# Performance work log

Hardware: AMD Instinct MI355X
Metric: run time of the kernel (lower is better)

Reference implementation:

```python
"""Hybrid decoder layer (Hymba-style parallel head groups) with adaLN conditioning.

One layer:
  mod = SiLU(c) @ W_ada + b_ada -> (shift1, scale1, gate1, shift2, scale2, gate2)
  h   = RMSNorm(x) * (1 + scale1) + shift1
  u   = h @ W_in  (single combined projection; columns split among head groups)
    conv group (1024 ch):  y_conv = B * causal_depthwise_conv3(C * H)
    NSA group (8 heads x 128, 2 kv heads): compressed / selected / sliding-window
        branches, each with its own K/V columns, combined by sigmoid gates
  x   = x + gate1 * ([RMSNorm(y_conv) | RMSNorm(y_nsa)] @ W_out)
  h   = RMSNorm(x) * (1 + scale2) + shift2
  x   = x + gate2 * (relu(h @ W1)^2 @ W2)
Output: RMSNorm(x).
Inputs: x (BATCH, SEQ, D_MODEL), c (BATCH, D_MODEL), per-layer weights stacked on a
leading DEPTH axis. Output: (BATCH, SEQ, D_MODEL).
"""
import jax, jax.numpy as jnp
from jax import lax
import numpy as np

D_MODEL = 2048
BATCH = 4
SEQ = 8192
DEPTH = 1

D_MIX = D_MODEL
D_CONV = D_MIX // 2
CONV_WIDTH = 3
N_HEADS = 8
HEAD_DIM = 128
D_ATTN = N_HEADS * HEAD_DIM
N_KV_HEADS = 2
GQA_GROUP = N_HEADS // N_KV_HEADS
D_KV = N_KV_HEADS * HEAD_DIM
N_BRANCH = 3
CMP_LEN = 32
CMP_STRIDE = 16
CMP_HIDDEN = 256
SLC_LEN = 64
N_SLC = 16
WINDOW = 512
Q_BLOCK = 128
ROPE_THETA = 10000.0
D_FF = 4 * D_MODEL
EPS = 1e-6
FORCE_BONUS = 1e4
D_IN = 3 * D_CONV + D_ATTN + 2 * N_BRANCH * D_KV + N_BRANCH * N_HEADS


def rms_norm(x, g):
    xf = x.astype(jnp.float32)
    y = xf * lax.rsqrt(jnp.mean(xf * xf, axis=-1, keepdims=True) + EPS)
    return (y * g.astype(jnp.float32)).astype(x.dtype)


def modulate(h, shift, scale):
    return h * (1 + scale[:, None, :]) + shift[:, None, :]


def rope_tables(seq):
    inv = ROPE_THETA ** (-jnp.arange(0, HEAD_DIM, 2, dtype=jnp.float32) / HEAD_DIM)
    ang = jnp.arange(seq, dtype=jnp.float32)[:, None] * inv[None, :]
    return jnp.cos(ang), jnp.sin(ang)


def apply_rope(x, cos, sin):
    xf = x.astype(jnp.float32)
    x1, x2 = jnp.split(xf, 2, axis=-1)
    c = cos[:, None, :]
    s = sin[:, None, :]
    return jnp.concatenate([x1 * c - x2 * s, x2 * c + x1 * s], axis=-1).astype(x.dtype)


def masked_softmax(s, mask):
    s = jnp.where(mask, s, jnp.finfo(jnp.float32).min)
    p = jax.nn.softmax(s, axis=-1)
    return jnp.where(mask, p, 0.0)


def split_points():
    sizes = [D_CONV, D_CONV, D_CONV, D_ATTN] + [D_KV] * (2 * N_BRANCH) + [N_BRANCH * N_HEADS]
    return [int(v) for v in np.cumsum(sizes)[:-1]]


def short_conv_mixer(u_b, u_c, u_h, conv_w, conv_b):
    v = u_c * u_h
    S = v.shape[1]
    vp = jnp.pad(v, ((0, 0), (CONV_WIDTH - 1, 0), (0, 0)))
    z = conv_b + sum(conv_w[k] * vp[:, k:k + S] for k in range(CONV_WIDTH))
    return u_b * z


def compress(kv, pe, w1, w2):
    S = kv.shape[2]
    n_cmp = (S - CMP_LEN) // CMP_STRIDE + 1
    idx = jnp.arange(n_cmp)[:, None] * CMP_STRIDE + jnp.arange(CMP_LEN)[None, :]
    blocks = kv[:, :, idx, :] + pe
    flat = blocks.reshape(blocks.shape[:3] + (CMP_LEN * HEAD_DIM,))
    return jax.nn.gelu(flat @ w1) @ w2


def nsa_attention(q, k_cmp, v_cmp, k_slc, v_slc, k_win, v_win, gates):
    B, _, S, _ = q.shape
    n_cmp = k_cmp.shape[2]
    n_slc = S // SLC_LEN
    top = min(N_SLC, n_slc)
    n_qb = S // Q_BLOCK
    scale = HEAD_DIM ** -0.5
    cmp_end = jnp.arange(n_cmp) * CMP_STRIDE + CMP_LEN - 1
    ci = jnp.arange(n_cmp)[:, None]
    sj = jnp.arange(n_slc)[None, :]
    cmp_to_slc = ((ci * CMP_STRIDE <= sj * SLC_LEN + SLC_LEN - 1)
                  & (ci * CMP_STRIDE + CMP_LEN - 1 >= sj * SLC_LEN)).astype(jnp.float32)
    k_blocks = k_slc.reshape(B, N_KV_HEADS, n_slc, SLC_LEN, HEAD_DIM)
    v_blocks = v_slc.reshape(B, N_KV_HEADS, n_slc, SLC_LEN, HEAD_DIM)
    pad = ((0, 0), (0, 0), (WINDOW, 0), (0, 0))
    k_wp = jnp.pad(k_win, pad)
    v_wp = jnp.pad(v_win, pad)
    bi = jnp.arange(B)[:, None, None, None]
    gi = jnp.arange(N_KV_HEADS)[None, :, None, None]
    blk_ids = jnp.arange(n_slc)[None, :]
    in_blk = jnp.arange(SLC_LEN)

    def one_block(qb):
        qs = qb * Q_BLOCK
        t = qs + jnp.arange(Q_BLOCK)
        qbk = lax.dynamic_slice_in_dim(q, qs, Q_BLOCK, axis=2).reshape(
            B, N_KV_HEADS, GQA_GROUP, Q_BLOCK, HEAD_DIM)
        s = jnp.einsum('bgrqd,bgnd->bgrqn', qbk, k_cmp).astype(jnp.float32) * scale
        p_cmp = masked_softmax(s, cmp_end[None, :] <= t[:, None])
        o_cmp = jnp.einsum('bgrqn,bgnd->bgrqd', p_cmp.astype(v_cmp.dtype), v_cmp)
        imp = jnp.einsum('bgrqn,nj->bgqj', p_cmp, cmp_to_slc)
        cur = (t // SLC_LEN)[:, None]
        valid = blk_ids * SLC_LEN <= t[:, None]
        forced = (blk_ids == 0) | (blk_ids == cur) | (blk_ids == cur - 1)
        score = jnp.where(valid, imp + jnp.where(forced, FORCE_BONUS, 0.0), -1.0)
        _, sel = lax.top_k(score, top)
        k_sel = k_blocks[bi, gi, sel].reshape(B, N_KV_HEADS, Q_BLOCK, top * SLC_LEN, HEAD_DIM)
        v_sel = v_blocks[bi, gi, sel].reshape(B, N_KV_HEADS, Q_BLOCK, top * SLC_LEN, HEAD_DIM)
        pos = (sel[..., None] * SLC_LEN + in_blk).reshape(B, N_KV_HEADS, Q_BLOCK, top * SLC_LEN)
        s = jnp.einsum('bgrqd,bgqkd->bgrqk', qbk, k_sel).astype(jnp.float32) * scale
        p = masked_softmax(s, (pos <= t[:, None])[:, :, None])
        o_slc = jnp.einsum('bgrqk,bgqkd->bgrqd', p.astype(v_sel.dtype), v_sel)
        kw = lax.dynamic_slice_in_dim(k_wp, qs, WINDOW + Q_BLOCK, axis=2)
        vw = lax.dynamic_slice_in_dim(v_wp, qs, WINDOW + Q_BLOCK, axis=2)
        kpos = (qs - WINDOW + jnp.arange(WINDOW + Q_BLOCK))[None, :]
        wmask = (kpos >= 0) & (kpos <= t[:, None]) & (kpos > t[:, None] - WINDOW)
        s = jnp.einsum('bgrqd,bgkd->bgrqk', qbk, kw).astype(jnp.float32) * scale
        p = masked_softmax(s, wmask)
        o_win = jnp.einsum('bgrqk,bgkd->bgrqd', p.astype(vw.dtype), vw)
        g = lax.dynamic_slice_in_dim(gates, qs, Q_BLOCK, axis=1).reshape(
            B, Q_BLOCK, N_KV_HEADS, GQA_GROUP, N_BRANCH).transpose(0, 2, 3, 1, 4)
        return g[..., 0:1] * o_cmp + g[..., 1:2] * o_slc + g[..., 2:3] * o_win

    out = lax.map(one_block, jnp.arange(n_qb))
    return out.transpose(1, 0, 4, 2, 3, 5).reshape(B, S, D_ATTN)


def setup_inputs(seed: int = 0) -> dict:
    key = jax.random.key(seed)
    ks = jax.random.split(key, 24)
    f32 = jnp.float32

    def nrm(k, shape, s):
        return jax.random.normal(k, shape, f32) * s

    L = DEPTH
    return {
        "x": nrm(ks[0], (BATCH, SEQ, D_MODEL), 1.0),
        "c": nrm(ks[1], (BATCH, D_MODEL), 1.0),
        "w_ada": nrm(ks[2], (L, D_MODEL, 6 * D_MODEL), 0.5 * D_MODEL ** -0.5),
        "b_ada": nrm(ks[3], (L, 6 * D_MODEL), 0.02),
        "norm1_g": 1.0 + nrm(ks[4], (L, D_MODEL), 0.02),
        "w_in": nrm(ks[5], (L, D_MODEL, D_IN), D_MODEL ** -0.5),
        "conv_w": nrm(ks[6], (L, CONV_WIDTH, D_CONV), CONV_WIDTH ** -0.5),
        "conv_b": nrm(ks[7], (L, D_CONV), 0.02),
        "cmp_pe_k": nrm(ks[8], (L, CMP_LEN, HEAD_DIM), 0.1),
        "cmp_pe_v": nrm(ks[9], (L, CMP_LEN, HEAD_DIM), 0.1),
        "cmp_w1_k": nrm(ks[10], (L, CMP_LEN * HEAD_DIM, CMP_HIDDEN), (CMP_LEN * HEAD_DIM) ** -0.5),
        "cmp_w2_k": nrm(ks[11], (L, CMP_HIDDEN, HEAD_DIM), CMP_HIDDEN ** -0.5),
        "cmp_w1_v": nrm(ks[12], (L, CMP_LEN * HEAD_DIM, CMP_HIDDEN), (CMP_LEN * HEAD_DIM) ** -0.5),
        "cmp_w2_v": nrm(ks[13], (L, CMP_HIDDEN, HEAD_DIM), CMP_HIDDEN ** -0.5),
        "gnorm_conv_g": 1.0 + nrm(ks[14], (L, D_CONV), 0.02),
        "gnorm_attn_g": 1.0 + nrm(ks[15], (L, D_ATTN), 0.02),
        "w_out": nrm(ks[16], (L, D_MIX, D_MODEL), D_MIX ** -0.5),
        "norm2_g": 1.0 + nrm(ks[17], (L, D_MODEL), 0.02),
        "w_ff1": nrm(ks[18], (L, D_MODEL, D_FF), D_MODEL ** -0.5),
        "w_ff2": nrm(ks[19], (L, D_FF, D_MODEL), D_FF ** -0.5),
        "normf_g": 1.0 + nrm(ks[20], (D_MODEL,), 0.02),
    }


def reference(x, c, w_ada, b_ada, norm1_g, w_in, conv_w, conv_b, cmp_pe_k, cmp_pe_v,
              cmp_w1_k, cmp_w2_k, cmp_w1_v, cmp_w2_v, gnorm_conv_g, gnorm_attn_g,
              w_out, norm2_g, w_ff1, w_ff2, normf_g):
    B, S, _ = x.shape
    cos, sin = rope_tables(S)
    mod_all = jnp.einsum('bd,ldm->lbm', jax.nn.silu(c), w_ada) + b_ada[:, None, :]
    cuts = split_points()

    def kv_heads(t, rope):
        t = t.reshape(B, S, N_KV_HEADS, HEAD_DIM)
        if rope:
            t = apply_rope(t, cos, sin)
        return t.transpose(0, 2, 1, 3)

    for l in range(DEPTH):
        sh1, sc1, g1, sh2, sc2, g2 = jnp.split(mod_all[l], 6, axis=-1)
        h = modulate(rms_norm(x, norm1_g[l]), sh1, sc1)
        u = h @ w_in[l]
        u_b, u_c, u_h, q, kc, vc, ksl, vsl, kwn, vwn, gl = jnp.split(u, cuts, axis=-1)
        y_conv = short_conv_mixer(u_b, u_c, u_h, conv_w[l], conv_b[l])
        q = apply_rope(q.reshape(B, S, N_HEADS, HEAD_DIM), cos, sin).transpose(0, 2, 1, 3)
        k_cmp = compress(kv_heads(kc, True), cmp_pe_k[l], cmp_w1_k[l], cmp_w2_k[l])
        v_cmp = compress(kv_heads(vc, False), cmp_pe_v[l], cmp_w1_v[l], cmp_w2_v[l])
        gates = jax.nn.sigmoid(gl.astype(jnp.float32)).astype(x.dtype).reshape(
            B, S, N_HEADS, N_BRANCH)
        y_attn = nsa_attention(q, k_cmp, v_cmp, kv_heads(ksl, True), kv_heads(vsl, False),
                               kv_heads(kwn, True), kv_heads(vwn, False), gates)
        mixed = jnp.concatenate([rms_norm(y_conv, gnorm_conv_g[l]),
                                 rms_norm(y_attn, gnorm_attn_g[l])], axis=-1)
        x = x + g1[:, None, :] * (mixed @ w_out[l])
        h = modulate(rms_norm(x, norm2_g[l]), sh2, sc2)
        x = x + g2[:, None, :] * (jnp.square(jax.nn.relu(h @ w_ff1[l])) @ w_ff2[l])
    return rms_norm(x, normf_g)
```

## Files before the change

kernel.hip:

```cpp
#include <hip/hip_runtime.h>
#include <hip/hip_cooperative_groups.h>
#include <cstdint>
#include <cstdio>
namespace cg = cooperative_groups;

#ifndef ONE_LAUNCH
#define ONE_LAUNCH 1
#endif
#ifndef FAST_ATTN
#define FAST_ATTN 1
#endif

#define LAS __attribute__((address_space(3)))
typedef _Float16 h16;
typedef _Float16 half8 __attribute__((ext_vector_type(8)));
typedef _Float16 half4 __attribute__((ext_vector_type(4)));
typedef _Float16 half2v __attribute__((ext_vector_type(2)));
typedef float f32x4 __attribute__((ext_vector_type(4)));
typedef float f32x2 __attribute__((ext_vector_type(2)));
typedef unsigned u32x4 __attribute__((ext_vector_type(4)));
typedef unsigned u32x2 __attribute__((ext_vector_type(2)));

constexpr int NB = 4, SEQ = 8192, NT = NB * SEQ, DM = 2048, DIN = 5656, DINP = 5888, DFF = 8192;
constexpr int OFF_UB = 0, OFF_UC = 1024, OFF_UH = 2048, OFF_Q = 3072, OFF_KC = 4096, OFF_VC = 4352, OFF_KS = 4608, OFF_VS = 4864,
              OFF_KW = 5120, OFF_VW = 5376, OFF_GL = 5632;
constexpr float EPS = 1e-6f;
constexpr int NTHR = 512;
constexpr int LDS_BYTES = 136 * 1024;

constexpr size_t WS_BAR   = 0;
constexpr size_t WS_BAR_BYTES = 16384;
constexpr size_t WS_MOD   = 16384;
constexpr size_t WS_B1P   = WS_MOD + (size_t)4 * 12288 * 4;
constexpr size_t WS_WIN   = WS_B1P + (size_t)2 * 32 * 256 * 4;
constexpr size_t WS_WOUT  = WS_WIN + (size_t)DINP * DM * 2;
constexpr size_t WS_W1    = WS_WOUT + (size_t)DM * DM * 2;
constexpr size_t WS_W2    = WS_W1 + (size_t)DFF * DM * 2;
constexpr size_t WS_CW1K  = WS_W2 + (size_t)DFF * DM * 2;
constexpr size_t WS_CW1V  = WS_CW1K + (size_t)256 * 4096 * 2;
constexpr size_t WS_CW2K  = WS_CW1V + (size_t)256 * 4096 * 2;
constexpr size_t WS_CW2V  = WS_CW2K + (size_t)128 * 256 * 2;
constexpr size_t WS_KCMP  = WS_CW2V + (size_t)128 * 256 * 2;
constexpr size_t WS_VCMP  = WS_KCMP + (size_t)8 * 512 * 128 * 2;
constexpr size_t WS_H     = WS_VCMP + (size_t)8 * 512 * 128 * 2;
constexpr size_t WS_BIG   = WS_H + (size_t)NT * DM * 2;
constexpr size_t WS_U     = WS_BIG;
constexpr size_t WS_YACC  = WS_U + (size_t)NT * DINP * 2;
constexpr size_t WS_HID   = WS_BIG;
constexpr size_t WS_END   = WS_BIG + (size_t)NT * DFF * 2;
static_assert(WS_YACC + (size_t)NT * 1024 * 4 <= WS_END, "ws map");
static_assert(WS_END <= (size_t)1073741824, "ws map fits 4x largest tensor");
static_assert(WS_WIN % 256 == 0 && WS_H % 256 == 0 && WS_BIG % 256 == 0 && WS_YACC % 256 == 0, "alignment");

namespace pg8 {
constexpr int BM = 256, BK = 64, HALF = 128, HTB = HALF * BK * 2, STAGE_BYTES = 8 * HTB, NXCD = 8, WGM = 8;
__host__ __device__ __forceinline__ int lds_byte(int r, int c) { const int st = (r >> 4) * 2 + (c >> 5), rr = r & 15, cc = c & 31, ob = rr * 64 + cc * 2; return st * 1024 + (ob ^ (((ob >> 9) & 1) << 5)); }
__host__ __device__ __forceinline__ void stage_rc(int b, int& R, int& C) { const int st = b / 1024, sb = b % 1024, swz = sb ^ (((sb >> 9) & 1) << 5); R = (st >> 1) * 16 + swz / 64; C = (st & 1) * 32 + (swz % 64) / 2; }
__host__ __device__ __forceinline__ int perm32(int rho) { const int n = rho >> 4, i = rho & 15; return 8 * (i >> 2) + 4 * n + (i & 3); }

struct Unit { int pm, pn; };
struct Gemm { const h16* A; const h16* Bt; int M, N, K; };

struct StaticOrder {
    int nM, nN, nwg, G, c;
    __host__ __device__ void init(int M, int N, int G_, int c_) { nM = M / BM; nN = N / BM; nwg = nM * nN; G = G_; c = c_; }
    __host__ __device__ bool next(int i, Unit& u) const {
        const long L = (long)i * G + c; if (L >= nwg) return false;
        int wgid = (int)L; { const int q = nwg / NXCD, r = nwg % NXCD, xcd = wgid % NXCD, off = wgid / NXCD; wgid = (xcd < r ? xcd * (q + 1) : r * (q + 1) + (xcd - r) * q) + off; }
        const int nig = WGM * nN, gid = wgid / nig, fm = gid * WGM, gsz = (nM - fm) < WGM ? (nM - fm) : WGM;
        u.pm = fm + ((wgid % nig) % gsz); u.pn = (wgid % nig) / gsz; return true;
    }
    __device__ __forceinline__ void a_ready(const Unit&) const {}
    __device__ __forceinline__ void done(const Unit&) const {}
};

__device__ __forceinline__ unsigned pk_h2(float lo, float hi) { half2v v; v.x = (h16)lo; v.y = (h16)hi; return __builtin_bit_cast(unsigned, v); }

template <int ACT> struct EpiF16 {
    static constexpr bool PERM = true, AFTER_DRAIN = false;
    h16* O; int ldc;
    __device__ __forceinline__ void operator()(const f32x4 (&acc)[2][2][4][2], const Unit& u, int wr, int wc, int fr, int fq) const {
        const int row0 = u.pm * BM + wr * 64 + fr; const int col0 = u.pn * BM + wc * 32 + 8 * fq;
#pragma unroll
        for (int ai = 0; ai < 2; ++ai)
#pragma unroll
            for (int m = 0; m < 4; ++m) { h16* rowp = O + (size_t)(row0 + ai * HALF + m * 16) * ldc + col0;
#pragma unroll
                for (int bj = 0; bj < 2; ++bj) { f32x4 v0 = acc[ai][bj][m][0], v1 = acc[ai][bj][m][1];
                    if (ACT == 1) {
#pragma unroll
                        for (int j = 0; j < 4; ++j) { const float a = fmaxf(v0[j], 0.f), b = fmaxf(v1[j], 0.f); v0[j] = a * a; v1[j] = b * b; } }
                    u32x4 w; w.x = pk_h2(v0[0], v0[1]); w.y = pk_h2(v0[2], v0[3]); w.z = pk_h2(v1[0], v1[1]); w.w = pk_h2(v1[2], v1[3]);
                    *(u32x4*)(rowp + bj * HALF) = w; } }
    }
};
struct EpiRes {
    static constexpr bool PERM = false, AFTER_DRAIN = false;
    const float* base; float* out; const float* gate; int gate_ld;
    __device__ __forceinline__ void operator()(const f32x4 (&acc)[2][2][4][2], const Unit& u, int wr, int wc, int fr, int fq) const {
        const int row0 = u.pm * BM + wr * 64 + fr, col0 = u.pn * BM + wc * 32 + 4 * fq; const int b = (u.pm * BM) / SEQ;
        f32x4 gv[2][2];
#pragma unroll
        for (int bj = 0; bj < 2; ++bj)
#pragma unroll
            for (int n = 0; n < 2; ++n) gv[bj][n] = *(const f32x4*)(gate + (size_t)b * gate_ld + col0 + bj * HALF + n * 16);
#pragma unroll
        for (int ai = 0; ai < 2; ++ai)
#pragma unroll
            for (int m = 0; m < 4; ++m) { const size_t ro = (size_t)(row0 + ai * HALF + m * 16) * DM + col0;
#pragma unroll
                for (int bj = 0; bj < 2; ++bj)
#pragma unroll
                    for (int n = 0; n < 2; ++n) { const f32x4 bv = *(const f32x4*)(base + ro + bj * HALF + n * 16);
                        *(f32x4*)(out + ro + bj * HALF + n * 16) = bv + gv[bj][n] * acc[ai][bj][m][n]; } }
    }
};

template <class Epi, class Sched>
__device__ __forceinline__ void gemm_phase(LAS unsigned char* lds, const Gemm g, const Sched& S, const Epi& E) {
    const int tid = threadIdx.x, wid = __builtin_amdgcn_readfirstlane(tid >> 6), lane = tid & 63, wr = wid >> 2, wc = wid & 3, fr = lane & 15, fq = lane >> 4;
    const int K = g.K, nt = K / BK;
    unsigned voffA[2], voffB[2];
#pragma unroll
    for (int i = 0; i < 2; ++i) { int R, C; stage_rc(tid * 16 + i * 8192, R, C); const int Rb = Epi::PERM ? ((R & ~31) + perm32(R & 31)) : R;
        voffA[i] = (unsigned)(R * K + C) * 2u; voffB[i] = (unsigned)(Rb * K + C) * 2u; }
    const size_t kstep = (size_t)(BK * 2);
    const size_t hstep = (size_t)HALF * K * 2;
    const size_t tstep = 2 * hstep;
    const unsigned ldsw = (unsigned)wid * 1024u;
    const int aoff = lds_byte(wr * 64 + fr, fq * 8), boff = lds_byte(wc * 32 + fr, fq * 8);
#define PG8_SA(b, h) (((b) * 2 + (h)) * HTB)
#define PG8_SB(b, h) ((4 + (b) * 2 + (h)) * HTB)
#define PG8_STAGE(bufoff, gbase, voff) do { _Pragma("unroll") for (int _i = 0; _i < 2; ++_i) \
        __builtin_amdgcn_global_load_lds((const unsigned*)((const char*)(gbase) + (voff)[_i]), (LAS unsigned*)(lds + (bufoff) + ldsw + _i * 8192), 16, 0, 0); } while (0)
#define PG8_LDA(dst, b, h) do { _Pragma("unroll") for (int m = 0; m < 4; ++m) _Pragma("unroll") for (int k = 0; k < 2; ++k) dst[m][k] = *(const LAS half8*)(lds + PG8_SA(b, h) + aoff + m * 2048 + k * 1024); } while (0)
#define PG8_LDB(dst, b, h) do { _Pragma("unroll") for (int n = 0; n < 2; ++n) _Pragma("unroll") for (int k = 0; k < 2; ++k) dst[n][k] = *(const LAS half8*)(lds + PG8_SB(b, h) + boff + n * 2048 + k * 1024); } while (0)
#define PG8_MMA(ai, bj, At, Bt) do { __builtin_amdgcn_s_setprio(1); _Pragma("unroll") for (int m = 0; m < 4; ++m) _Pragma("unroll") for (int n = 0; n < 2; ++n) _Pragma("unroll") for (int k = 0; k < 2; ++k) \
        acc[ai][bj][m][n] = __builtin_amdgcn_mfma_f32_16x16x32_f16(Bt[n][k], At[m][k], acc[ai][bj][m][n], 0, 0, 0); __builtin_amdgcn_s_setprio(0); } while (0)
#define PG8_WAIT_V(n) asm volatile("s_waitcnt vmcnt(" #n ")" ::: "memory")
#define PG8_WAIT_L(n) asm volatile("s_waitcnt lgkmcnt(" #n ")" ::: "memory")
#define PG8_BAR __builtin_amdgcn_s_barrier()
#define PG8_SCHED __builtin_amdgcn_sched_barrier(0)
    Unit cur, nxt; int ui = 0;
    if (!S.next(0, cur)) return;
    f32x4 acc[2][2][4][2];
#pragma unroll
    for (int a = 0; a < 2; ++a)
#pragma unroll
        for (int b = 0; b < 2; ++b)
#pragma unroll
            for (int m = 0; m < 4; ++m)
#pragma unroll
                for (int n = 0; n < 2; ++n) acc[a][b][m][n] = (f32x4){0.f, 0.f, 0.f, 0.f};
    half8 At[4][2], B0[2][2], B1[2][2];
    const char* cA = (const char*)g.A + (size_t)cur.pm * tstep; const char* cB = (const char*)g.Bt + (size_t)cur.pn * tstep;
    S.a_ready(cur);
    PG8_STAGE(PG8_SB(0, 0), cB, voffB); PG8_STAGE(PG8_SA(0, 0), cA, voffA); PG8_STAGE(PG8_SB(0, 1), cB + hstep, voffB); PG8_STAGE(PG8_SA(0, 1), cA + hstep, voffA);
    if (wr == 1) PG8_BAR;
    PG8_WAIT_V(4); PG8_BAR;
    PG8_STAGE(PG8_SB(1, 0), cB + kstep, voffB); PG8_STAGE(PG8_SA(1, 0), cA + kstep, voffA); PG8_STAGE(PG8_SB(1, 1), cB + hstep + kstep, voffB);
    PG8_WAIT_V(6); PG8_BAR;
    for (;;) {
        const bool has_next = S.next(ui + 1, nxt);
        const char* nA = has_next ? (const char*)g.A + (size_t)nxt.pm * tstep : cA; const char* nB = has_next ? (const char*)g.Bt + (size_t)nxt.pn * tstep : cB;
        for (int t = 0; t < nt; t += 2) {
            const bool last = (t == nt - 2);
            const char* a1 = cA + (size_t)(t + 1) * kstep;
            const char* a2 = last ? nA : cA + (size_t)(t + 2) * kstep; const char* b2 = last ? nB : cB + (size_t)(t + 2) * kstep;
            const char* a3 = a2 + kstep; const char* b3 = b2 + kstep;
            if (last && has_next) S.a_ready(nxt);
            PG8_LDB(B0, 0, 0); PG8_SCHED; PG8_LDA(At, 0, 0); PG8_STAGE(PG8_SA(1, 1), a1 + hstep, voffA);
            PG8_WAIT_L(8); PG8_BAR; PG8_WAIT_L(0); PG8_MMA(0, 0, At, B0); PG8_BAR; PG8_SCHED;
            PG8_LDB(B1, 0, 1); PG8_STAGE(PG8_SB(0, 0), b2, voffB);
            PG8_BAR; PG8_WAIT_L(0); PG8_MMA(0, 1, At, B1); PG8_BAR;
            PG8_LDA(At, 0, 1); PG8_STAGE(PG8_SA(0, 0), a2, voffA);
            PG8_BAR; PG8_WAIT_L(0); PG8_MMA(1, 0, At, B0); PG8_BAR; PG8_SCHED;
            PG8_STAGE(PG8_SB(0, 1), b2 + hstep, voffB);
            PG8_WAIT_V(6); PG8_BAR; PG8_MMA(1, 1, At, B1); PG8_BAR;
            PG8_LDB(B0, 1, 0); PG8_SCHED; PG8_LDA(At, 1, 0); PG8_STAGE(PG8_SA(0, 1), a2 + hstep, voffA);
            PG8_WAIT_L(8); PG8_BAR; PG8_WAIT_L(0); PG8_MMA(0, 0, At, B0); PG8_BAR; PG8_SCHED;
            PG8_LDB(B1, 1, 1); PG8_STAGE(PG8_SB(1, 0), b3, voffB);
            PG8_BAR; PG8_WAIT_L(0); PG8_MMA(0, 1, At, B1); PG8_BAR;
            PG8_LDA(At, 1, 1); PG8_STAGE(PG8_SA(1, 0), a3, voffA);
            PG8_BAR; PG8_WAIT_L(0); PG8_MMA(1, 0, At, B0); PG8_BAR; PG8_SCHED;
            PG8_STAGE(PG8_SB(1, 1), b3 + hstep, voffB);
            PG8_WAIT_V(6); PG8_BAR; PG8_MMA(1, 1, At, B1); PG8_BAR;
        }
        E(acc, cur, wr, wc, fr, fq); S.done(cur);
        if (!has_next) break;
#pragma unroll
        for (int a = 0; a < 2; ++a)
#pragma unroll
            for (int b = 0; b < 2; ++b)
#pragma unroll
                for (int m = 0; m < 4; ++m)
#pragma unroll
                    for (int n = 0; n < 2; ++n) acc[a][b][m][n] = (f32x4){0.f, 0.f, 0.f, 0.f};
        cur = nxt; cA = nA; cB = nB; ++ui;
    }
    PG8_WAIT_V(0);
    if (wr == 0) PG8_BAR;
    PG8_BAR;
#undef PG8_SA
#undef PG8_SB
#undef PG8_STAGE
#undef PG8_LDA
#undef PG8_LDB
#undef PG8_MMA
#undef PG8_WAIT_V
#undef PG8_WAIT_L
#undef PG8_BAR
#undef PG8_SCHED
}
}

__device__ __forceinline__ float wave_sum(float v) {
#pragma unroll
    for (int o = 1; o < 64; o <<= 1) v += __shfl_xor(v, o);
    return v;
}
__device__ __forceinline__ float wave_max(float v) {
#pragma unroll
    for (int o = 1; o < 64; o <<= 1) v = fmaxf(v, __shfl_xor(v, o));
    return v;
}
__device__ __forceinline__ float bcast_lane(float v, int j) { return __builtin_bit_cast(float, __builtin_amdgcn_readlane(__builtin_bit_cast(int, v), j)); }

struct Ptrs {
    const float* in[21]; float* out; unsigned char* ws;
};

constexpr int P0_ADA = 192, P0_B1 = 64;
constexpr int P0_TWIN = 32 * 23, P0_TWOUT = 32 * 8, P0_TW1 = 32 * 32, P0_TW2 = 128 * 8, P0_TC1 = 64 * 1, P0_TC2 = 4 * 1;
constexpr int P0_OFF_B1 = P0_ADA, P0_OFF_TWIN = P0_OFF_B1 + P0_B1, P0_OFF_TWOUT = P0_OFF_TWIN + P0_TWIN, P0_OFF_TW1 = P0_OFF_TWOUT + P0_TWOUT,
              P0_OFF_TW2 = P0_OFF_TW1 + P0_TW1, P0_OFF_TC1K = P0_OFF_TW2 + P0_TW2, P0_OFF_TC1V = P0_OFF_TC1K + P0_TC1, P0_OFF_TC2K = P0_OFF_TC1V + P0_TC1,
              P0_OFF_TC2V = P0_OFF_TC2K + P0_TC2, P0_ITEMS = P0_OFF_TC2V + P0_TC2;

__device__ __forceinline__ void transpose_tile(const float* __restrict__ W, int K, int N, int Nout, h16* __restrict__ Wt, int item, LAS float* scr, int tid) {
    const int nkt = K / 64; const int kt = item % nkt, ntl = item / nkt;
    { const int c4 = tid & 63, r = tid >> 6; f32x4 v[8];
#pragma unroll
      for (int i = 0; i < 8; ++i) { const int k = kt * 64 + r + 8 * i, n = ntl * 256 + 4 * c4;
          v[i] = (f32x4){0.f, 0.f, 0.f, 0.f}; if (n < N) v[i] = *(const f32x4*)(W + (size_t)k * N + n); }
#pragma unroll
      for (int i = 0; i < 8; ++i) *(LAS f32x4*)(scr + (r + 8 * i) * 260 + 4 * c4) = v[i]; }
    __syncthreads();
    { const int n = tid >> 1, hf = tid & 1;
      if (ntl * 256 + n < Nout) {
#pragma unroll
          for (int q = 0; q < 4; ++q) { half8 o;
#pragma unroll
              for (int j = 0; j < 8; ++j) o[j] = (h16)scr[(32 * hf + 8 * q + j) * 260 + n];
              *(half8*)(Wt + (size_t)(ntl * 256 + n) * K + kt * 64 + 32 * hf + 8 * q) = o; } } }
    __syncthreads();
}

__device__ __forceinline__ void p0_prologue(const Ptrs& P, LAS unsigned char* lds, int G, int bid) {
    const int tid = threadIdx.x;
    LAS float* scr = (LAS float*)lds;
    unsigned char* ws = P.ws;
    for (int it = bid; it < P0_ITEMS; it += G) {
        if (it < P0_ADA) {
            LAS float* sc = scr;
            LAS float* red = scr + 8192;
            const float* c = P.in[1];
            for (int i = tid; i < 8192; i += NTHR) { const float v = c[i]; sc[i] = v / (1.f + __expf(-v)); }
            __syncthreads();
            const int cl = tid & 15, kg = tid >> 4;
            f32x4 a0 = {0, 0, 0, 0}, a1 = a0, a2 = a0, a3 = a0;
            const float* W = P.in[2] + 64 * it + 4 * cl;
#pragma unroll 4
            for (int k = kg; k < 2048; k += 32) { const f32x4 w = *(const f32x4*)(W + (size_t)k * 12288);
                a0 += sc[k] * w; a1 += sc[2048 + k] * w; a2 += sc[4096 + k] * w; a3 += sc[6144 + k] * w; }
#pragma unroll
            for (int j = 0; j < 4; ++j) { red[(kg * 4 + 0) * 64 + 4 * cl + j] = a0[j]; red[(kg * 4 + 1) * 64 + 4 * cl + j] = a1[j];
                red[(kg * 4 + 2) * 64 + 4 * cl + j] = a2[j]; red[(kg * 4 + 3) * 64 + 4 * cl + j] = a3[j]; }
            __syncthreads();
            if (tid < 256) { const int b = tid >> 6, col = tid & 63; float s = 0.f;
                for (int q = 0; q < 32; ++q) s += red[(q * 4 + b) * 64 + col];
                ((float*)(ws + WS_MOD))[b * 12288 + 64 * it + col] = s + P.in[3][64 * it + col]; }
            __syncthreads();
        } else if (it < P0_OFF_TWIN) {
            const int q = it - P0_OFF_B1, kv = q >> 5, part = q & 31;
            const float* pe = P.in[8 + kv]; const float* W1 = P.in[kv ? 12 : 10];
            const int col = tid & 255, kh = tid >> 8; float s = 0.f;
            for (int k = 128 * part + 64 * kh; k < 128 * part + 64 * kh + 64; ++k) s += pe[k] * W1[(size_t)k * 256 + col];
            scr[tid] = s; __syncthreads();
            if (tid < 256) ((float*)(ws + WS_B1P))[(kv * 32 + part) * 256 + tid] = scr[tid] + scr[tid + 256];
            __syncthreads();
        } else if (it < P0_OFF_TWOUT) transpose_tile(P.in[5], DM, DIN, DINP, (h16*)(ws + WS_WIN), it - P0_OFF_TWIN, scr, tid);
        else if (it < P0_OFF_TW1)     transpose_tile(P.in[16], DM, DM, DM, (h16*)(ws + WS_WOUT), it - P0_OFF_TWOUT, scr, tid);
        else if (it < P0_OFF_TW2)     transpose_tile(P.in[18], DM, DFF, DFF, (h16*)(ws + WS_W1), it - P0_OFF_TW1, scr, tid);
        else if (it < P0_OFF_TC1K)    transpose_tile(P.in[19], DFF, DM, DM, (h16*)(ws + WS_W2), it - P0_OFF_TW2, scr, tid);
        else if (it < P0_OFF_TC1V)    transpose_tile(P.in[10], 4096, 256, 256, (h16*)(ws + WS_CW1K), it - P0_OFF_TC1K, scr, tid);
        else if (it < P0_OFF_TC2K)    transpose_tile(P.in[12], 4096, 256, 256, (h16*)(ws + WS_CW1V), it - P0_OFF_TC1V, scr, tid);
        else if (it < P0_OFF_TC2V)    transpose_tile(P.in[11], 256, 128, 128, (h16*)(ws + WS_CW2K), it - P0_OFF_TC2K, scr, tid);
        else                          transpose_tile(P.in[13], 256, 128, 128, (h16*)(ws + WS_CW2V), it - P0_OFF_TC2V, scr, tid);
    }
}

__device__ __forceinline__ void norm_mod_rows(const float* __restrict__ X, const float* __restrict__ gw, const float* __restrict__ mod, int sh_off, int sc_off,
                                              h16* __restrict__ H, int G, int bid) {
    const int lane = threadIdx.x & 63, wave = threadIdx.x >> 6;
    for (int r = bid * 8 + wave; r < NT; r += G * 8) {
        const int b = r >> 13; const float* xr = X + (size_t)r * DM; f32x4 v[8]; float ss = 0.f;
#pragma unroll
        for (int i = 0; i < 8; ++i) { v[i] = *(const f32x4*)(xr + 4 * (lane + 64 * i)); ss += v[i][0] * v[i][0] + v[i][1] * v[i][1] + v[i][2] * v[i][2] + v[i][3] * v[i][3]; }
        ss = wave_sum(ss); const float rstd = rsqrtf(ss * (1.f / DM) + EPS);
        const float* mb = mod + (size_t)b * 12288;
#pragma unroll
        for (int i = 0; i < 8; ++i) { const int c = 4 * (lane + 64 * i);
            const f32x4 g = *(const f32x4*)(gw + c), sh = *(const f32x4*)(mb + sh_off + c), sc = *(const f32x4*)(mb + sc_off + c);
            const f32x4 o = (v[i] * rstd) * g * (1.f + sc) + sh;
            u32x2 w; w.x = pg8::pk_h2(o[0], o[1]); w.y = pg8::pk_h2(o[2], o[3]);
            *(u32x2*)(H + (size_t)r * DM + c) = w; }
    }
}
__device__ __forceinline__ void final_norm_rows(float* __restrict__ X, const float* __restrict__ gw, int G, int bid) {
    const int lane = threadIdx.x & 63, wave = threadIdx.x >> 6;
    for (int r = bid * 8 + wave; r < NT; r += G * 8) {
        float* xr = X + (size_t)r * DM; f32x4 v[8]; float ss = 0.f;
#pragma unroll
        for (int i = 0; i < 8; ++i) { v[i] = *(const f32x4*)(xr + 4 * (lane + 64 * i)); ss += v[i][0] * v[i][0] + v[i][1] * v[i][1] + v[i][2] * v[i][2] + v[i][3] * v[i][3]; }
        ss = wave_sum(ss); const float rstd = rsqrtf(ss * (1.f / DM) + EPS);
#pragma unroll
        for (int i = 0; i < 8; ++i) { const int c = 4 * (lane + 64 * i); const f32x4 g = *(const f32x4*)(gw + c); *(f32x4*)(xr + c) = (v[i] * rstd) * g; }
    }
}

__device__ __forceinline__ void post_u_rows(const Ptrs& P, int G, int bid) {
    const int lane = threadIdx.x & 63, wave = threadIdx.x >> 6;
    h16* U = (h16*)(P.ws + WS_U); h16* MIX = (h16*)(P.ws + WS_H);
    const float* cw = P.in[6]; const float* cb = P.in[7]; const float* gcv = P.in[14];
    const int hsel = lane >> 3, c8 = lane & 7;
    float inv[8];
#pragma unroll
    for (int e = 0; e < 8; ++e) inv[e] = (float)exp2(-(double)(8 * c8 + e) * (13.287712379549449 / 64.0));
    for (int r = bid * 8 + wave; r < NT; r += G * 8) {
        const int pos = r & (SEQ - 1); h16* u = U + (size_t)r * DINP;
        float cs[8], sn[8];
#pragma unroll
        for (int e = 0; e < 8; ++e) { const float ang = (float)pos * inv[e];
            double rev = (double)ang * 0.15915494309189535; rev -= __builtin_rint(rev);
            const float rf = (float)rev; cs[e] = __builtin_amdgcn_cosf(rf); sn[e] = __builtin_amdgcn_sinf(rf); }
#pragma unroll
        for (int rd = 0; rd < 2; ++rd) {
            const int base = rd == 0 ? OFF_Q + 128 * hsel : (hsel < 2 ? OFF_KC + 128 * hsel : (hsel < 4 ? OFF_KS + 128 * (hsel - 2) : OFF_KW + 128 * (hsel - 4)));
            if (rd == 0 || hsel < 6) {
                const half8 x1 = *(const half8*)(u + base + 8 * c8), x2 = *(const half8*)(u + base + 64 + 8 * c8); half8 o1, o2;
#pragma unroll
                for (int e = 0; e < 8; ++e) { const float a = (float)x1[e], bq = (float)x2[e]; o1[e] = (h16)(a * cs[e] - bq * sn[e]); o2[e] = (h16)(bq * cs[e] + a * sn[e]); }
                *(half8*)(u + base + 8 * c8) = o1; *(half8*)(u + base + 64 + 8 * c8) = o2; }
        }
        float y[16]; float ss = 0.f;
#pragma unroll
        for (int hf = 0; hf < 2; ++hf) {
            const int ch = 512 * hf + 8 * lane;
            const half8 ub = *(const half8*)(u + OFF_UB + ch), c0 = *(const half8*)(u + OFF_UC + ch), h0 = *(const half8*)(u + OFF_UH + ch);
            half8 c1 = c0 * (h16)0, h1 = c1, c2 = c1, h2 = c1;
            if (pos >= 1) { c1 = *(const half8*)(u - DINP + OFF_UC + ch); h1 = *(const half8*)(u - DINP + OFF_UH + ch); }
            if (pos >= 2) { c2 = *(const half8*)(u - 2 * DINP + OFF_UC + ch); h2 = *(const half8*)(u - 2 * DINP + OFF_UH + ch); }
#pragma unroll
            for (int j = 0; j < 8; ++j) {
                const float v0 = (float)c0[j] * (float)h0[j], v1 = (float)c1[j] * (float)h1[j], v2 = (float)c2[j] * (float)h2[j];
                const float z = cb[ch + j] + cw[ch + j] * v2 + cw[1024 + ch + j] * v1 + cw[2048 + ch + j] * v0;
                const float yy = (float)ub[j] * z; y[8 * hf + j] = yy; ss += yy * yy; }
        }
        ss = wave_sum(ss); const float rstd = rsqrtf(ss * (1.f / 1024.f) + EPS);
#pragma unroll
        for (int hf = 0; hf < 2; ++hf) { const int ch = 512 * hf + 8 * lane; half8 o;
#pragma unroll
            for (int j = 0; j < 8; ++j) o[j] = (h16)(y[8 * hf + j] * rstd * gcv[ch + j]);
            *(half8*)(MIX + (size_t)r * DM + ch) = o; }
    }
}

__device__ __forceinline__ float gelu_tanh(float x) {
    const float z = 0.7978845608028654f * (x + 0.044715f * x * x * x);
    const float e = __expf(2.f * z);
    const float th = 1.f - 2.f / (e + 1.f);
    return 0.5f * x * (1.f + th);
}
__device__ __forceinline__ void compress_phase(const Ptrs& P, LAS unsigned char* lds, int G, int bid) {
    const int tid = threadIdx.x, lane = tid & 63, w = tid >> 6, fr = lane & 15, fq = lane >> 4;
    const h16* U = (const h16*)(P.ws + WS_U);
    LAS h16* hid = (LAS h16*)lds;
    for (int unit = bid; unit < 256; unit += G) {
        const int kv = unit >> 7, bg = (unit >> 4) & 7, nb = unit & 15, b = bg >> 1, g = bg & 1, n0 = nb * 32;
        const h16* W1t = (const h16*)(P.ws + (kv ? WS_CW1V : WS_CW1K));
        const h16* W2t = (const h16*)(P.ws + (kv ? WS_CW2V : WS_CW2K));
        const float* b1p = (const float*)(P.ws + WS_B1P) + kv * 32 * 256;
        h16* OUT = (h16*)(P.ws + (kv ? WS_VCMP : WS_KCMP)) + (size_t)bg * 512 * 128;
        const int coff = (kv ? OFF_VC : OFF_KC) + g * 128;
        f32x4 acc[2][2];
#pragma unroll
        for (int i = 0; i < 2; ++i)
#pragma unroll
            for (int j = 0; j < 2; ++j) acc[i][j] = (f32x4){0.f, 0.f, 0.f, 0.f};
        half8 fa[2][4][2], fb[2][4][2];
        half8 zero8;
#pragma unroll
        for (int j = 0; j < 8; ++j) zero8[j] = (h16)0.f;
        const h16* arow[2]; bool aok0[2];
#pragma unroll
        for (int mt = 0; mt < 2; ++mt) arow[mt] = U + (size_t)(b * SEQ + 16 * (n0 + 16 * mt + fr)) * DINP + coff + 8 * fq;
        const h16* brow[2];
#pragma unroll
        for (int nt = 0; nt < 2; ++nt) brow[nt] = W1t + (size_t)(32 * w + 16 * nt + fr) * 4096 + 8 * fq;
        (void)aok0;
#define CP_LOAD(buf_, pos_) do { _Pragma("unroll") for (int ks = 0; ks < 4; ++ks) { \
            _Pragma("unroll") for (int mt = 0; mt < 2; ++mt) { const int tok = 16 * (n0 + 16 * mt + fr) + (pos_); \
                fa[buf_][ks][mt] = tok < SEQ ? *(const half8*)(arow[mt] + (size_t)(pos_) * DINP + 32 * ks) : zero8; } \
            _Pragma("unroll") for (int nt = 0; nt < 2; ++nt) fb[buf_][ks][nt] = *(const half8*)(brow[nt] + (pos_) * 128 + 32 * ks); } } while (0)
#define CP_MMA(buf_) do { _Pragma("unroll") for (int ks = 0; ks < 4; ++ks) _Pragma("unroll") for (int mt = 0; mt < 2; ++mt) _Pragma("unroll") for (int nt = 0; nt < 2; ++nt) \
            acc[mt][nt] = __builtin_amdgcn_mfma_f32_16x16x32_f16(fa[buf_][ks][mt], fb[buf_][ks][nt], acc[mt][nt], 0, 0, 0); } while (0)
        CP_LOAD(0, 0);
#pragma unroll 1
        for (int pos = 0; pos < 32; pos += 2) {
            CP_LOAD(1, pos + 1);
            CP_MMA(0);
            if (pos + 2 < 32) CP_LOAD(0, pos + 2);
            CP_MMA(1);
        }
#undef CP_LOAD
#undef CP_MMA
#pragma unroll
        for (int nt = 0; nt < 2; ++nt) { const int col = 32 * w + 16 * nt + fr; float bias = 0.f;
            for (int q = 0; q < 32; ++q) bias += b1p[q * 256 + col];
#pragma unroll
            for (int mt = 0; mt < 2; ++mt)
#pragma unroll
                for (int j = 0; j < 4; ++j) hid[(16 * mt + 4 * fq + j) * 264 + col] = (h16)gelu_tanh(acc[mt][nt][j] + bias); }
        __syncthreads();
        f32x4 acc2[2]; acc2[0] = (f32x4){0.f, 0.f, 0.f, 0.f}; acc2[1] = acc2[0];
#pragma unroll
        for (int ks = 0; ks < 8; ++ks) {
            const half8 bb = *(const half8*)(W2t + (size_t)(16 * w + fr) * 256 + 32 * ks + 8 * fq);
#pragma unroll
            for (int mt = 0; mt < 2; ++mt) { const half8 a = *(const LAS half8*)(hid + (16 * mt + fr) * 264 + 32 * ks + 8 * fq);
                acc2[mt] = __builtin_amdgcn_mfma_f32_16x16x32_f16(a, bb, acc2[mt], 0, 0, 0); }
        }
#pragma unroll
        for (int mt = 0; mt < 2; ++mt)
#pragma unroll
            for (int j = 0; j < 4; ++j) OUT[(size_t)(n0 + 16 * mt + 4 * fq + j) * 128 + 16 * w + fr] = (h16)acc2[mt][j];
        __syncthreads();
    }
}

__device__ __forceinline__ void dot4(const h16* __restrict__ kp, const LAS float* qf, float (&s)[4]) {
    s[0] = s[1] = s[2] = s[3] = 0.f;
#pragma unroll 4
    for (int c = 0; c < 16; ++c) { const half8 kk = *(const half8*)(kp + 8 * c);
#pragma unroll
        for (int j = 0; j < 8; ++j) { const float kf = (float)kk[j];
            s[0] += qf[8 * c + j] * kf; s[1] += qf[128 + 8 * c + j] * kf; s[2] += qf[256 + 8 * c + j] * kf; s[3] += qf[384 + 8 * c + j] * kf; } }
}
__device__ __forceinline__ void attn_simple(const Ptrs& P, LAS unsigned char* lds, int G, int bid) {
    const int lane = threadIdx.x & 63, wave = threadIdx.x >> 6;
    const h16* U = (const h16*)(P.ws + WS_U); float* Y = (float*)(P.ws + WS_YACC);
    LAS float* qf = (LAS float*)lds + wave * 1280;
    LAS float* pbar = qf + 512;
    LAS float* impv = pbar + 512;
    const float scale = 0.08838834764831845f;
    for (int wu = bid * 8 + wave; wu < NB * 2 * SEQ; wu += G * 8) {
        const int b = wu >> 14, g = (wu >> 13) & 1, t = wu & (SEQ - 1);
        const size_t row = (size_t)b * SEQ + t; const h16* urow = U + row * DINP;
#pragma unroll
        for (int hh = 0; hh < 4; ++hh) { const half2v q2 = *(const half2v*)(urow + OFF_Q + (4 * g + hh) * 128 + 2 * lane); qf[hh * 128 + 2 * lane] = (float)q2.x; qf[hh * 128 + 2 * lane + 1] = (float)q2.y; }
        float gt[4][3];
#pragma unroll
        for (int hh = 0; hh < 4; ++hh)
#pragma unroll
            for (int br = 0; br < 3; ++br) { const float x = (float)urow[OFF_GL + (4 * g + hh) * 3 + br]; gt[hh][br] = 1.f / (1.f + __expf(-x)); }
        f32x2 y[4];
#pragma unroll
        for (int hh = 0; hh < 4; ++hh) y[hh] = (f32x2){0.f, 0.f};
        const int nvalid = t >= 31 ? ((t - 31) >> 4) + 1 : 0;
        const h16* KC = (const h16*)(P.ws + WS_KCMP) + (size_t)(b * 2 + g) * 512 * 128;
        const h16* VC = (const h16*)(P.ws + WS_VCMP) + (size_t)(b * 2 + g) * 512 * 128;
        {
            float p[8][4];
#pragma unroll
            for (int c = 0; c < 8; ++c) { const int n = 64 * c + lane; float s[4] = {0.f, 0.f, 0.f, 0.f};
                if (64 * c < nvalid) dot4(KC + (size_t)n * 128, qf, s);
#pragma unroll
                for (int hh = 0; hh < 4; ++hh) p[c][hh] = n < nvalid ? s[hh] * scale : -3.0e38f; }
#pragma unroll
            for (int hh = 0; hh < 4; ++hh) { float m = -3.0e38f;
#pragma unroll
                for (int c = 0; c < 8; ++c) m = fmaxf(m, p[c][hh]);
                m = wave_max(m); float l = 0.f;
#pragma unroll
                for (int c = 0; c < 8; ++c) { const int n = 64 * c + lane; const float e = n < nvalid ? __expf(p[c][hh] - m) : 0.f; p[c][hh] = e; l += e; }
                l = wave_sum(l); const float il = l > 0.f ? 1.f / l : 0.f;
#pragma unroll
                for (int c = 0; c < 8; ++c) p[c][hh] *= il; }
#pragma unroll
            for (int c = 0; c < 8; ++c) pbar[64 * c + lane] = (p[c][0] + p[c][1]) + (p[c][2] + p[c][3]);
            f32x2 o[4];
#pragma unroll
            for (int hh = 0; hh < 4; ++hh) o[hh] = (f32x2){0.f, 0.f};
#pragma unroll
            for (int c = 0; c < 8; ++c) {
                if (64 * c < nvalid) { const int je = (nvalid - 64 * c) < 64 ? (nvalid - 64 * c) : 64;
                    for (int j = 0; j < je; ++j) { const half2v v2 = *(const half2v*)(VC + (size_t)(64 * c + j) * 128 + 2 * lane); const f32x2 vf = {(float)v2.x, (float)v2.y};
#pragma unroll
                        for (int hh = 0; hh < 4; ++hh) o[hh] += bcast_lane(p[c][hh], j) * vf; } } }
#pragma unroll
            for (int hh = 0; hh < 4; ++hh) y[hh] += gt[hh][0] * o[hh];
        }
        unsigned long long sel_lo, sel_hi;
        {
            const int cur = t >> 6;
            float sc2[2];
#pragma unroll
            for (int q = 0; q < 2; ++q) { const int j = lane + 64 * q; float im = 0.f;
#pragma unroll
                for (int d = -1; d <= 3; ++d) { const int n = 4 * j + d; if (n >= 0 && n < 512) im += pbar[n]; }
                const bool valid = 64 * j <= t; const bool forced = (j == 0) || (j == cur) || (j == cur - 1);
                sc2[q] = valid ? im + (forced ? 1.0e4f : 0.f) : -1.f; impv[j] = sc2[q]; }
            int rk0 = 0, rk1 = 0;
            for (int j = 0; j < 128; ++j) { const float v = impv[j];
                rk0 += (v > sc2[0] || (v == sc2[0] && j < lane)) ? 1 : 0;
                rk1 += (v > sc2[1] || (v == sc2[1] && j < lane + 64)) ? 1 : 0; }
            sel_lo = __ballot(rk0 < 16 && 64 * lane <= t);
            sel_hi = __ballot(rk1 < 16 && 64 * (lane + 64) <= t);
        }
#pragma unroll 1
        for (int br = 1; br < 3; ++br) {
            const h16* KB = U + (size_t)b * SEQ * DINP + (br == 1 ? OFF_KS : OFF_KW) + g * 128;
            const h16* VB = U + (size_t)b * SEQ * DINP + (br == 1 ? OFF_VS : OFF_VW) + g * 128;
            float m[4], l[4]; f32x2 o[4];
#pragma unroll
            for (int hh = 0; hh < 4; ++hh) { m[hh] = -1.0e30f; l[hh] = 0.f; o[hh] = (f32x2){0.f, 0.f}; }
            const int nchunk = br == 1 ? 128 : 8; const int wstart = t - 511;
#pragma unroll 1
            for (int ci = 0; ci < nchunk; ++ci) {
                int p0;
                if (br == 1) { const bool on = ci < 64 ? ((sel_lo >> ci) & 1ull) : ((sel_hi >> (ci - 64)) & 1ull); if (!on) continue; p0 = 64 * ci; }
                else { p0 = wstart + 64 * ci; if (p0 + 63 < 0) continue; }
                const int pos = p0 + lane; const bool valid = pos >= 0 && pos <= t;
                float s[4] = {0.f, 0.f, 0.f, 0.f};
                if (valid) dot4(KB + (size_t)pos * DINP, qf, s);
                float pr[4];
#pragma unroll
                for (int hh = 0; hh < 4; ++hh) { const float sv = valid ? s[hh] * scale : -3.0e38f; const float mb = wave_max(sv); const float mn = fmaxf(m[hh], mb);
                    const float al = __expf(m[hh] - mn); const float e = valid ? __expf(sv - mn) : 0.f; pr[hh] = e;
                    l[hh] = l[hh] * al + wave_sum(e); o[hh] *= al; m[hh] = mn; }
                const int j0 = p0 < 0 ? -p0 : 0; const int je = (t - p0) < 63 ? (t - p0) : 63;
                for (int j = j0; j <= je; ++j) { const half2v v2 = *(const half2v*)(VB + (size_t)(p0 + j) * DINP + 2 * lane); const f32x2 vf = {(float)v2.x, (float)v2.y};
#pragma unroll
                    for (int hh = 0; hh < 4; ++hh) o[hh] += bcast_lane(pr[hh], j) * vf; }
            }
#pragma unroll
            for (int hh = 0; hh < 4; ++hh) y[hh] += (gt[hh][br] / l[hh]) * o[hh];
        }
#pragma unroll
        for (int hh = 0; hh < 4; ++hh) *(f32x2*)(Y + row * 1024 + (4 * g + hh) * 128 + 2 * lane) = y[hh];
    }
}


typedef short s16x4 __attribute__((ext_vector_type(4)));
typedef short s16x8 __attribute__((ext_vector_type(8)));
template <bool a0, bool a1> __device__ __forceinline__ void af_qk(const LAS unsigned char* kbuf, const unsigned (&kl)[4], const half8 (&qf)[2][4], f32x4 (&s)[2][4]) {
    const LAS unsigned char* ka[4];
    { int _ln; asm volatile("v_mov_b32 %0, %1" : "=v"(_ln) : "v"(kl[0]));
      const int fr_ = _ln & 15, e_ = (_ln >> 4) ^ fr_;
#pragma unroll
      for (int ks = 0; ks < 4; ++ks) ka[ks] = kbuf + fr_ * 256 + ((e_ ^ (4 * ks)) << 4); }
    half8 kf[2][4];
#pragma unroll
    for (int ks = 0; ks < 4; ++ks) kf[0][ks] = *(const LAS half8*)(ka[ks]);
#pragma unroll
    for (int kt = 0; kt < 4; ++kt) {
        if (kt < 3) {
#pragma unroll
            for (int ks = 0; ks < 4; ++ks) kf[(kt + 1) & 1][ks] = *(const LAS half8*)(ka[ks] + (kt + 1) * 4096); }
        s[0][kt] = (f32x4){0.f, 0.f, 0.f, 0.f}; s[1][kt] = (f32x4){0.f, 0.f, 0.f, 0.f};
#pragma unroll
        for (int ks = 0; ks < 4; ++ks) {
            if (a0) s[0][kt] = __builtin_amdgcn_mfma_f32_16x16x32_f16(kf[kt & 1][ks], qf[0][ks], s[0][kt], 0, 0, 0);
            if (a1) s[1][kt] = __builtin_amdgcn_mfma_f32_16x16x32_f16(kf[kt & 1][ks], qf[1][ks], s[1][kt], 0, 0, 0); }
        __builtin_amdgcn_sched_barrier(0);
    }
}
template <bool a0, bool a1> __device__ __forceinline__ void af_pv(const LAS unsigned char* vbuf, unsigned vl0, int z, const half8 (&pf)[2][2], f32x4 (&o)[2][8]) {
    typedef short v4i16_t __attribute__((ext_vector_type(4)));
    const LAS unsigned char* rb = vbuf + vl0;
    s16x4 vr[2][4];
#define AF_VLOAD(buf_, dt_) do { const LAS unsigned char* _ad = rb + (((dt_) ^ z) << 5); \
        vr[buf_][0] = __builtin_amdgcn_ds_read_tr16_b64_v4i16((LAS v4i16_t*)_ad); vr[buf_][1] = __builtin_amdgcn_ds_read_tr16_b64_v4i16((LAS v4i16_t*)(_ad + 4096)); \
        vr[buf_][2] = __builtin_amdgcn_ds_read_tr16_b64_v4i16((LAS v4i16_t*)(_ad + 8192)); vr[buf_][3] = __builtin_amdgcn_ds_read_tr16_b64_v4i16((LAS v4i16_t*)(_ad + 12288)); } while (0)
    AF_VLOAD(0, 0);
#pragma unroll
    for (int dt = 0; dt < 8; ++dt) {
        if (dt < 7) AF_VLOAD((dt + 1) & 1, dt + 1);
#pragma unroll
        for (int kp = 0; kp < 2; ++kp) {
            const s16x4 lo = vr[dt & 1][2 * kp], hi = vr[dt & 1][2 * kp + 1];
            s16x8 v8; v8[0] = lo[0]; v8[1] = lo[1]; v8[2] = lo[2]; v8[3] = lo[3]; v8[4] = hi[0]; v8[5] = hi[1]; v8[6] = hi[2]; v8[7] = hi[3];
            const half8 vf = __builtin_bit_cast(half8, v8);
            if (a0) o[0][dt] = __builtin_amdgcn_mfma_f32_16x16x32_f16(vf, pf[0][kp], o[0][dt], 0, 0, 0);
            if (a1) o[1][dt] = __builtin_amdgcn_mfma_f32_16x16x32_f16(vf, pf[1][kp], o[1][dt], 0, 0, 0);
        }
        __builtin_amdgcn_sched_barrier(0);
    }
#undef AF_VLOAD
}
__device__ __forceinline__ void af_maskraw(f32x4 (&s)[4], int mbase, int mstep, int fq, int hi, int lo) {
#pragma unroll
    for (int kt = 0; kt < 4; ++kt)
#pragma unroll
        for (int jj = 0; jj < 4; ++jj) { const int met = mbase + mstep * (16 * kt + 4 * fq + jj); s[kt][jj] = (met <= hi && met > lo) ? s[kt][jj] : -3.0e38f; }
}
__device__ __forceinline__ float af_colmax(const f32x4 (&s)[4]) {
    float v = -1.0e30f;
#pragma unroll
    for (int kt = 0; kt < 4; ++kt) v = fmaxf(v, fmaxf(fmaxf(s[kt][0], s[kt][1]), fmaxf(s[kt][2], s[kt][3])));
    v = fmaxf(v, __shfl_xor(v, 16)); v = fmaxf(v, __shfl_xor(v, 32)); return v;
}
__device__ __forceinline__ void af_pack(const f32x4 (&s)[4], half8 (&pf)[2]) {
#pragma unroll
    for (int kp = 0; kp < 2; ++kp) { half8 h;
#pragma unroll
        for (int jj = 0; jj < 4; ++jj) { h[jj] = (h16)s[2 * kp][jj]; h[4 + jj] = (h16)s[2 * kp + 1][jj]; }
        pf[kp] = h; }
}
__device__ __forceinline__ float af_rawmax(const f32x4 (&s)[4]) {
    float v = fmaxf(fmaxf(s[0][0], s[0][1]), fmaxf(s[0][2], s[0][3]));
#pragma unroll
    for (int kt = 1; kt < 4; ++kt) v = fmaxf(v, fmaxf(fmaxf(s[kt][0], s[kt][1]), fmaxf(s[kt][2], s[kt][3])));
    v = fmaxf(v, __shfl_xor(v, 16)); v = fmaxf(v, __shfl_xor(v, 32)); return v;
}
__device__ __forceinline__ void af_online_fast(f32x4 (&s)[4], bool colsel, float& m, float& l, f32x4 (&o)[8], half8 (&pf)[2], float SC) {
    const float mloc = colsel ? af_rawmax(s) * SC : -1.0e30f;
    const float mn = fmaxf(m, mloc); const float al = __builtin_amdgcn_exp2f(m - mn); m = mn;
    const float bias = colsel ? -mn : -1.0e30f; float ps = 0.f;
#pragma unroll
    for (int kt = 0; kt < 4; ++kt)
#pragma unroll
        for (int jj = 0; jj < 4; ++jj) { const float p = __builtin_amdgcn_exp2f(__builtin_fmaf(s[kt][jj], SC, bias)); s[kt][jj] = p; ps += p; }
    l = l * al + ps;
    if (__ballot(al != 1.f) != 0ull) {
#pragma unroll
        for (int dt = 0; dt < 8; ++dt) o[dt] *= al; }
    af_pack(s, pf);
}
__device__ __forceinline__ float af_write(float* Y, size_t row, int colbase, const f32x4 (&o)[8], float sc, bool accumulate) {
    float ss = 0.f;
#pragma unroll
    for (int dt = 0; dt < 8; ++dt) { float* p = Y + row * 1024 + colbase + 16 * dt; f32x4 v = o[dt] * sc; if (accumulate) v += *(const f32x4*)p; *(f32x4*)p = v;
        ss += (v[0] * v[0] + v[1] * v[1]) + (v[2] * v[2] + v[3] * v[3]); }
    return ss;
}
__device__ __forceinline__ float af_sigmoid(float x) { return 1.f / (1.f + __expf(-x)); }

template <bool A0, bool A1>
__device__ __forceinline__ void af_tile_online(const LAS unsigned char* stage, const unsigned (&kl)[4], unsigned vl0, int vz, const half8 (&qf)[2][4], f32x4 (&s)[2][4],
                                               float (&m)[2], float (&l)[2], f32x4 (&o)[2][8], bool needmask, int mbase, int fq, const int (&hi)[2], const int (&lo)[2], float SC) {
    af_qk<A0, A1>(stage, kl, qf, s);
    half8 pf[2][2];
    if (A0) { if (needmask) af_maskraw(s[0], mbase, 1, fq, hi[0], lo[0]); af_online_fast(s[0], hi[0] >= 0, m[0], l[0], o[0], pf[0], SC); } else { pf[0][0] = qf[0][0]; pf[0][1] = qf[0][0]; }
    if (A1) { if (needmask) af_maskraw(s[1], mbase, 1, fq, hi[1], lo[1]); af_online_fast(s[1], hi[1] >= 0, m[1], l[1], o[1], pf[1], SC); } else { pf[1][0] = qf[1][0]; pf[1][1] = qf[1][0]; }
    af_pv<A0, A1>(stage + 16384, vl0, vz, pf, o);
}
#define AF_ISSUE(st_, kb_, vb_, gs_, r0_, needv_) do { int _ln; asm volatile("v_mov_b32 %0, %1" : "=v"(_ln) : "v"(lane)); \
      _Pragma("unroll") for (int _c = 0; _c < 2; ++_c) { const int _row = 8 * w + 4 * _c + (_ln >> 4); \
      const h16* _kp = (kb_) + (size_t)((r0_) + _row) * (gs_) + (((_ln & 15) ^ (_row & 15)) << 3); \
      __builtin_amdgcn_global_load_lds((const unsigned*)_kp, (LAS unsigned*)(lds + (st_) * 32768 + (2 * w + _c) * 1024), 16, 0, 0); \
      if (needv_) { const h16* _vp = (vb_) + (size_t)((r0_) + _row) * (gs_) + (((_ln & 15) ^ (2 * (_row & 7))) << 3); \
      __builtin_amdgcn_global_load_lds((const unsigned*)_vp, (LAS unsigned*)(lds + (st_) * 32768 + 16384 + (2 * w + _c) * 1024), 16, 0, 0); } } } while (0)
#define AF_WAITV(n) asm volatile("s_waitcnt vmcnt(" #n ")" ::: "memory")
#define AF_BAR() do { __builtin_amdgcn_s_barrier(); asm volatile("" ::: "memory"); } while (0)

__device__ __forceinline__ void attn_fast(const Ptrs& P, LAS unsigned char* lds, int G, int bid) {
    const int tid = threadIdx.x, lane = tid & 63, w = __builtin_amdgcn_readfirstlane(tid >> 6), fr = lane & 15, fq = lane >> 4, qi = fr >> 2, hh = fr & 3;
    LAS float* IMP = (LAS float*)(lds + 98304) + w * (8 * 132);
    LAS unsigned* SELM = (LAS unsigned*)(lds + 132096);
    const h16* U = (const h16*)(P.ws + WS_U); float* Y = (float*)(P.ws + WS_YACC);
    const float SC = 0.08838834764831845f * 1.4426950408889634f;
    const int NEGBIG = -(1 << 30);
    unsigned kl[4]; kl[0] = (unsigned)lane; kl[1] = kl[2] = kl[3] = 0u;
    const int vz = (4 * fq + (fr >> 2)) & 7;
    const unsigned vl0 = (unsigned)((4 * fq + (fr >> 2)) * 256 + 8 * (fr & 1) + 16 * ((fr >> 1) & 1));
    const int nunits = (512 + G - 1) / G;
#pragma unroll 1
    for (int ui = 0; ui < nunits; ++ui) {
        int b, qb;
        if (G == 256) { const int idx = (bid & 1) * 32 + (bid >> 3); b = (bid & 7) >> 1; qb = ui == 0 ? 127 - idx : idx; }
        else { const int u = ui * G + bid; if (u >= 512) break;
               b = u >> 7; qb = (((u & 1) ^ ((u >> 8) & 1)) != 0) ? 127 - ((u >> 1) & 63) : ((u >> 1) & 63); }
#pragma unroll 1
        for (int g = 0; g < 2; ++g) {
            const int bg = 2 * b + g;
            int tq[2]; tq[0] = 64 * qb + 8 * w + qi; tq[1] = tq[0] + 4;
            const h16* Ub = U + (size_t)b * SEQ * DINP;
            half8 qf[2][4];
#pragma unroll
            for (int ct = 0; ct < 2; ++ct)
#pragma unroll
                for (int ks = 0; ks < 4; ++ks) qf[ct][ks] = *(const half8*)(Ub + (size_t)tq[ct] * DINP + OFF_Q + (4 * g + hh) * 128 + 32 * ks + 8 * fq);
            for (int i = lane; i < 8 * 132; i += 64) IMP[i] = 0.f;
            f32x4 s[2][4];
            const h16* KC = (const h16*)(P.ws + WS_KCMP) + (size_t)bg * 512 * 128;
            const h16* VC = (const h16*)(P.ws + WS_VCMP) + (size_t)bg * 512 * 128;
            const int ntc = ((4 * qb + 2) >> 6) + 1;
            float m[2], l[2];
            m[0] = m[1] = -1.0e30f; l[0] = l[1] = 0.f;
            AF_ISSUE(0, KC, VC, 128, 0, false);
            if (ntc > 1) AF_ISSUE(1, KC, VC, 128, 64, false);
#pragma unroll 1
            for (int T = 0; T < ntc; ++T) {
                if (T + 1 < ntc) AF_WAITV(2); else AF_WAITV(0);
                AF_BAR();
                if (T + 2 < ntc) AF_ISSUE((T + 2) % 3, KC, VC, 128, 64 * (T + 2), false);
                af_qk<true, true>(lds + (T % 3) * 32768, kl, qf, s);
#pragma unroll
                for (int ct = 0; ct < 2; ++ct) {
                    if (1024 * T + 1039 > 64 * qb) af_maskraw(s[ct], 1024 * T + 31, 16, fq, tq[ct], NEGBIG);
                    const float mn = fmaxf(m[ct], af_rawmax(s[ct]) * SC); const float al = __builtin_amdgcn_exp2f(m[ct] - mn); m[ct] = mn; float ps = 0.f;
#pragma unroll
                    for (int kt = 0; kt < 4; ++kt)
#pragma unroll
                        for (int jj = 0; jj < 4; ++jj) ps += __builtin_amdgcn_exp2f(__builtin_fmaf(s[ct][kt][jj], SC, -mn));
                    l[ct] = l[ct] * al + ps; }
            }
            float il[2];
#pragma unroll
            for (int ct = 0; ct < 2; ++ct) { float lt = l[ct]; lt += __shfl_xor(lt, 16); lt += __shfl_xor(lt, 32); il[ct] = lt > 0.f ? 1.f / lt : 0.f; }
            f32x4 o[2][8];
#pragma unroll
            for (int ct = 0; ct < 2; ++ct)
#pragma unroll
                for (int dt = 0; dt < 8; ++dt) o[ct][dt] = (f32x4){0.f, 0.f, 0.f, 0.f};
            AF_BAR();
            AF_ISSUE(0, KC, VC, 128, 0, true);
            if (ntc > 1) AF_ISSUE(1, KC, VC, 128, 64, true);
#pragma unroll 1
            for (int T = 0; T < ntc; ++T) {
                if (T + 1 < ntc) AF_WAITV(4); else AF_WAITV(0);
                AF_BAR();
                if (T + 2 < ntc) AF_ISSUE((T + 2) % 3, KC, VC, 128, 64 * (T + 2), true);
                af_qk<true, true>(lds + (T % 3) * 32768, kl, qf, s);
                half8 pf[2][2];
#pragma unroll
                for (int ct = 0; ct < 2; ++ct) {
                    if (1024 * T + 1039 > 64 * qb) af_maskraw(s[ct], 1024 * T + 31, 16, fq, tq[ct], NEGBIG);
#pragma unroll
                    for (int kt = 0; kt < 4; ++kt) {
#pragma unroll
                        for (int jj = 0; jj < 4; ++jj) s[ct][kt][jj] = __builtin_amdgcn_exp2f(__builtin_fmaf(s[ct][kt][jj], SC, -m[ct])) * il[ct];
                        float s4 = (s[ct][kt][0] + s[ct][kt][1]) + (s[ct][kt][2] + s[ct][kt][3]), s3 = s[ct][kt][3];
                        s4 += __shfl_xor(s4, 1); s4 += __shfl_xor(s4, 2); s3 += __shfl_xor(s3, 1); s3 += __shfl_xor(s3, 2);
                        if (hh == 0) { LAS float* ip = IMP + (4 * ct + qi) * 132 + 16 * T + 4 * kt + fq;
                            __hip_atomic_fetch_add(ip, s4, __ATOMIC_RELAXED, __HIP_MEMORY_SCOPE_WORKGROUP);
                            __hip_atomic_fetch_add(ip + 1, s3, __ATOMIC_RELAXED, __HIP_MEMORY_SCOPE_WORKGROUP); }
                    }
                    af_pack(s[ct], pf[ct]); }
                af_pv<true, true>(lds + (T % 3) * 32768 + 16384, vl0, vz, pf, o);
            }
#pragma unroll
            for (int ct = 0; ct < 2; ++ct) { int _ln; asm volatile("v_mov_b32 %0, %1" : "=v"(_ln) : "v"(lane));
                const int fr_ = _ln & 15, fq_ = _ln >> 4, hh_ = fr_ & 3;
                const size_t row = (size_t)b * SEQ + 64 * qb + 8 * w + 4 * ct + (fr_ >> 2);
                const float g0 = af_sigmoid((float)U[row * DINP + OFF_GL + (4 * g + hh_) * 3 + 0]);
                af_write(Y, row, (4 * g + hh_) * 128 + 4 * fq_, o[ct], g0, false); }
            __syncthreads();
#pragma unroll 1
            for (int ql = 0; ql < 8; ++ql) {
                LAS float* rowp = IMP + ql * 132;
                float sc0, sc1;
                { const int j = lane; const bool valid = j <= qb, forced = (j == 0) || (j == qb) || (j == qb - 1); const float v = rowp[j]; sc0 = valid ? v + (forced ? 1.0e4f : 0.f) : -1.f; rowp[j] = sc0; }
                { const int j = lane + 64; const bool valid = j <= qb, forced = (j == 0) || (j == qb) || (j == qb - 1); const float v = rowp[j]; sc1 = valid ? v + (forced ? 1.0e4f : 0.f) : -1.f; rowp[j] = sc1; }
                int r0 = 0, r1 = 0;
                for (int j4 = 0; j4 <= qb; j4 += 4) { const f32x4 v4 = *(const LAS f32x4*)(rowp + j4);
#pragma unroll
                    for (int e = 0; e < 4; ++e) { const int j = j4 + e; const float v = v4[e];
                        r0 += (v > sc0 || (v == sc0 && j < lane)) ? 1 : 0; r1 += (v > sc1 || (v == sc1 && j < lane + 64)) ? 1 : 0; } }
                const unsigned long long blo = __ballot(r0 < 16 && lane <= qb), bhi = __ballot(r1 < 16 && lane + 64 <= qb);
                if (lane == 0) { LAS unsigned* sp = SELM + (8 * w + ql) * 4; sp[0] = (unsigned)blo; sp[1] = (unsigned)(blo >> 32); sp[2] = (unsigned)bhi; sp[3] = (unsigned)(bhi >> 32); }
            }
            __syncthreads();
#pragma unroll 1
            for (int br = 1; br < 3; ++br) {
                const h16* KB = Ub + (br == 1 ? OFF_KS : OFF_KW) + g * 128;
                const h16* VB = Ub + (br == 1 ? OFF_VS : OFF_VW) + g * 128;
                const int j_lo = br == 1 ? 0 : (qb >= 8 ? qb - 8 : 0);
                const int nt = qb - j_lo + 1;
                m[0] = m[1] = -1.0e30f; l[0] = l[1] = 0.f;
#pragma unroll
                for (int ct = 0; ct < 2; ++ct)
#pragma unroll
                    for (int dt = 0; dt < 8; ++dt) o[ct][dt] = (f32x4){0.f, 0.f, 0.f, 0.f};
                AF_ISSUE(0, KB, VB, DINP, 64 * j_lo, true);
                if (nt > 1) AF_ISSUE(1, KB, VB, DINP, 64 * (j_lo + 1), true);
                if (nt > 2) AF_ISSUE(2, KB, VB, DINP, 64 * (j_lo + 2), true);
#pragma unroll 1
                for (int i = 0; i < nt; ++i) {
                    const int j = j_lo + i;
                    if (i + 2 < nt) AF_WAITV(8); else if (i + 1 < nt) AF_WAITV(4); else AF_WAITV(0);
                    AF_BAR();
                    if (i + 3 < nt) AF_ISSUE((i + 3) & 3, KB, VB, DINP, 64 * (j + 3), true);
                    int hi[2], lo[2]; bool act[2];
                    const bool needmask = (j == qb) || (br == 2 && 64 * j <= 64 * qb + 63 - 512);
#pragma unroll
                    for (int ct = 0; ct < 2; ++ct) {
                        if (br == 1) { const unsigned wd = SELM[(8 * w + 4 * ct + qi) * 4 + (j >> 5)]; const bool bit = (wd >> (j & 31)) & 1u;
                            act[ct] = __ballot(bit) != 0ull; hi[ct] = bit ? tq[ct] : -1; lo[ct] = NEGBIG; }
                        else { act[ct] = true; hi[ct] = tq[ct]; lo[ct] = tq[ct] - 512; }
                    }
                    const LAS unsigned char* stg = lds + (i & 3) * 32768;
                    if (act[0] && act[1]) af_tile_online<true, true>(stg, kl, vl0, vz, qf, s, m, l, o, needmask, 64 * j, fq, hi, lo, SC);
                    else if (act[0])      af_tile_online<true, false>(stg, kl, vl0, vz, qf, s, m, l, o, needmask, 64 * j, fq, hi, lo, SC);
                    else if (act[1])      af_tile_online<false, true>(stg, kl, vl0, vz, qf, s, m, l, o, needmask, 64 * j, fq, hi, lo, SC);
                }
#pragma unroll
                for (int ct = 0; ct < 2; ++ct) { int _ln; asm volatile("v_mov_b32 %0, %1" : "=v"(_ln) : "v"(lane));
                    const int fr_ = _ln & 15, fq_ = _ln >> 4, hh_ = fr_ & 3;
                    const size_t row = (size_t)b * SEQ + 64 * qb + 8 * w + 4 * ct + (fr_ >> 2);
                    float lt = l[ct]; lt += __shfl_xor(lt, 16); lt += __shfl_xor(lt, 32);
                    const float gg = af_sigmoid((float)U[row * DINP + OFF_GL + (4 * g + hh_) * 3 + br]);
                    (void)af_write(Y, row, (4 * g + hh_) * 128 + 4 * fq_, o[ct], lt > 0.f ? gg / lt : 0.f, true); }
                AF_BAR();
            }
        }
        {
            h16* MIX = (h16*)(P.ws + WS_H); const float* gw = P.in[15];
            int _ln; asm volatile("v_mov_b32 %0, %1" : "=v"(_ln) : "v"(lane));
            const int fr_ = _ln & 15, fq_ = _ln >> 4, hh_ = fr_ & 3;
#pragma unroll 1
            for (int ct = 0; ct < 2; ++ct) {
                const size_t row = (size_t)b * SEQ + 64 * qb + 8 * w + 4 * ct + (fr_ >> 2);
                float sv = 0.f;
#pragma unroll 1
                for (int g2 = 0; g2 < 2; ++g2)
#pragma unroll
                    for (int dt = 0; dt < 8; ++dt) { const f32x4 v = *(const f32x4*)(Y + row * 1024 + (4 * g2 + hh_) * 128 + 16 * dt + 4 * fq_);
                        sv += (v[0] * v[0] + v[1] * v[1]) + (v[2] * v[2] + v[3] * v[3]); }
                sv += __shfl_xor(sv, 1); sv += __shfl_xor(sv, 2); sv += __shfl_xor(sv, 16); sv += __shfl_xor(sv, 32);
                const float rstd = rsqrtf(sv * (1.f / 1024.f) + EPS);
#pragma unroll 1
                for (int g2 = 0; g2 < 2; ++g2)
#pragma unroll
                    for (int dt = 0; dt < 8; ++dt) { const int ch = (4 * g2 + hh_) * 128 + 16 * dt + 4 * fq_;
                        const f32x4 v = *(const f32x4*)(Y + row * 1024 + ch); const f32x4 gv = *(const f32x4*)(gw + ch); const f32x4 ov = v * rstd * gv;
                        u32x2 wv; wv.x = pg8::pk_h2(ov[0], ov[1]); wv.y = pg8::pk_h2(ov[2], ov[3]);
                        *(u32x2*)(MIX + row * DM + 1024 + ch) = wv; }
            }
        }
    }
}

__device__ __forceinline__ void attn_norm_rows(const Ptrs& P, int G, int bid) {
    const int lane = threadIdx.x & 63, wave = threadIdx.x >> 6;
    const float* Y = (const float*)(P.ws + WS_YACC); h16* MIX = (h16*)(P.ws + WS_H); const float* gw = P.in[15];
    for (int r = bid * 8 + wave; r < NT; r += G * 8) {
        f32x4 v[4]; float ss = 0.f;
#pragma unroll
        for (int i = 0; i < 4; ++i) { v[i] = *(const f32x4*)(Y + (size_t)r * 1024 + 4 * (lane + 64 * i)); ss += v[i][0] * v[i][0] + v[i][1] * v[i][1] + v[i][2] * v[i][2] + v[i][3] * v[i][3]; }
        ss = wave_sum(ss); const float rstd = rsqrtf(ss * (1.f / 1024.f) + EPS);
#pragma unroll
        for (int i = 0; i < 4; ++i) { const int c = 4 * (lane + 64 * i); const f32x4 g = *(const f32x4*)(gw + c); const f32x4 o = v[i] * rstd * g;
            u32x2 w; w.x = pg8::pk_h2(o[0], o[1]); w.y = pg8::pk_h2(o[2], o[3]);
            *(u32x2*)(MIX + (size_t)r * DM + 1024 + c) = w; }
    }
}


#define XB_TMO      128
#define XB_XCNT(j)  (256  + 64 * (j))
#define XB_XSUB(j)  (1280 + 64 * (j))
#define XB_XGEN(j)  (2304 + 64 * (j))
#define XB_TOP      3328
#define XB_TOPGEN   3392
#define XCD_BAR_WORDS 3456
#define XB_SPIN_CAP (1u << 18)
__device__ __forceinline__ unsigned xb_ld(unsigned* p)              { return __hip_atomic_load(p, __ATOMIC_RELAXED, __HIP_MEMORY_SCOPE_AGENT); }
__device__ __forceinline__ unsigned xb_add(unsigned* p, unsigned v) { return __hip_atomic_fetch_add(p, v, __ATOMIC_RELAXED, __HIP_MEMORY_SCOPE_AGENT); }
__device__ __forceinline__ unsigned xb_xcc_id() { return (unsigned)__builtin_amdgcn_s_getreg((3 << 11) | 20) & 0xFu; }
#define XB_SPIN(cond, bar) do { unsigned _sp = 0; while (cond) { __builtin_amdgcn_s_sleep(1); \
    if ((++_sp & 255u) == 0u) { if (xb_ld(&(bar)[XB_TMO])) break; if (_sp > XB_SPIN_CAP) { atomicAdd(&(bar)[XB_TMO], 1u); break; } } } } while (0)
struct XcdBarrier { unsigned* bar; unsigned x; volatile LAS unsigned* st; };
__device__ __forceinline__ XcdBarrier xcd_barrier_post(unsigned* bar, volatile LAS unsigned* st) {
    XcdBarrier b; b.bar = bar; b.x = xb_xcc_id(); b.st = st;
    if (threadIdx.x == 0) (void)xb_add(&bar[XB_XCNT(b.x)], 1u);
    return b;
}
__device__ __forceinline__ void xcd_barrier_complete(unsigned* bar, unsigned x, unsigned& nloc, unsigned& nx) {
    const unsigned G = gridDim.x * gridDim.y * gridDim.z;
    unsigned sum, cnt, mine, sp = 0u;
    for (;;) {
        sum = 0u; cnt = 0u; mine = 0u;
#pragma unroll
        for (unsigned j = 0; j < 16; ++j) { const unsigned c = xb_ld(&bar[XB_XCNT(j)]); sum += c; cnt += (c > 0u) ? 1u : 0u; mine = (j == x) ? c : mine; }
        if (sum == G) break;
        __builtin_amdgcn_s_sleep(1);
        if ((++sp & 255u) == 0u) { if (xb_ld(&bar[XB_TMO])) break; if (sp > XB_SPIN_CAP) { atomicAdd(&bar[XB_TMO], 1u); break; } }
    }
    nloc = mine > 0u ? mine : 1u; nx = cnt > 0u ? cnt : 1u;
}
__device__ __forceinline__ void xcd_barrier(const XcdBarrier& b) {
    asm volatile("s_waitcnt vmcnt(0)" ::: "memory");
    __syncthreads();
    if (threadIdx.x == 0) {
        unsigned* bar = b.bar;
        __builtin_amdgcn_s_waitcnt(0);
        unsigned nloc = b.st[0], nx = b.st[1];
        if (nloc == 0u) { xcd_barrier_complete(bar, b.x, nloc, nx); b.st[0] = nloc; b.st[1] = nx; }
        const unsigned old = xb_add(&bar[XB_XSUB(b.x)], 1u);
        const unsigned gen = old / nloc;
        if (old + 1u == (gen + 1u) * nloc) {
            __builtin_amdgcn_fence(__ATOMIC_RELEASE, "agent");
            asm volatile("s_waitcnt vmcnt(0)" ::: "memory");
            const unsigned og = xb_add(&bar[XB_TOP], 1u);
            const unsigned tg = og / nx;
            if (og + 1u == (tg + 1u) * nx) xb_add(&bar[XB_TOPGEN], 1u);
            else XB_SPIN(xb_ld(&bar[XB_TOPGEN]) == tg, bar);
            __builtin_amdgcn_fence(__ATOMIC_ACQUIRE, "agent");
            xb_add(&bar[XB_XGEN(b.x)], 1u);
            asm volatile("s_waitcnt vmcnt(0)" ::: "memory");
        } else {
            XB_SPIN(xb_ld(&bar[XB_XGEN(b.x)]) == gen, bar);
            __builtin_amdgcn_fence(__ATOMIC_ACQUIRE, "agent");
            asm volatile("s_waitcnt vmcnt(0)" ::: "memory");
        }
    }
    __syncthreads();
}

constexpr int NPHASE = 12;
struct Args { Ptrs p; int ph_lo, ph_hi; };

__global__ void __launch_bounds__(NTHR, 2) mega(Args args) {
    extern __shared__ __attribute__((aligned(16))) unsigned char lds_raw[];
    LAS unsigned char* lds = (LAS unsigned char*)lds_raw;
    const Ptrs& P = args.p;
    const int G = gridDim.x, bid = blockIdx.x;
    unsigned char* ws = P.ws;
    const float* mod = (const float*)(ws + WS_MOD);
    const int lo = args.ph_lo, hi = args.ph_hi;
    volatile LAS unsigned* MISC = (volatile LAS unsigned*)(lds + LDS_BYTES - 64);
    if (threadIdx.x < 16) MISC[threadIdx.x] = 0u;
    __syncthreads();
    XcdBarrier xbar; xbar.bar = (unsigned*)(ws + WS_BAR); xbar.x = 0; xbar.st = MISC;
    if (hi - lo > 1) xbar = xcd_barrier_post((unsigned*)(ws + WS_BAR), MISC);
#define PHASE_BEGIN(n) if (lo <= (n) && (n) < hi) {
#define PHASE_END(n) if ((n) + 1 < hi) { if (G != 256) cg::this_grid().sync(); else xcd_barrier(xbar); } }
    PHASE_BEGIN(0) p0_prologue(P, lds, G, bid); PHASE_END(0)
    PHASE_BEGIN(1) norm_mod_rows(P.in[0], P.in[4], mod, 0, 2048, (h16*)(ws + WS_H), G, bid); PHASE_END(1)
    PHASE_BEGIN(2) { pg8::Gemm g{(const h16*)(ws + WS_H), (const h16*)(ws + WS_WIN), NT, DINP, DM}; pg8::StaticOrder S; S.init(NT, DINP, G, bid);
                  pg8::EpiF16<0> E{(h16*)(ws + WS_U), DINP}; pg8::gemm_phase(lds, g, S, E); } PHASE_END(2)
    PHASE_BEGIN(3) post_u_rows(P, G, bid); PHASE_END(3)
    PHASE_BEGIN(4) compress_phase(P, lds, G, bid); PHASE_END(4)
#if FAST_ATTN
    PHASE_BEGIN(5) attn_fast(P, lds, G, bid); PHASE_END(5)
#else
    PHASE_BEGIN(5) PHASE_END(5)
#endif
    PHASE_BEGIN(7) { pg8::Gemm g{(const h16*)(ws + WS_H), (const h16*)(ws + WS_WOUT), NT, DM, DM}; pg8::StaticOrder S; S.init(NT, DM, G, bid);
                  pg8::EpiRes E{P.in[0], P.out, mod + 2 * 2048, 12288}; pg8::gemm_phase(lds, g, S, E); } PHASE_END(7)
    PHASE_BEGIN(8) norm_mod_rows(P.out, P.in[17], mod, 3 * 2048, 4 * 2048, (h16*)(ws + WS_H), G, bid); PHASE_END(8)
    PHASE_BEGIN(9) { pg8::Gemm g{(const h16*)(ws + WS_H), (const h16*)(ws + WS_W1), NT, DFF, DM}; pg8::StaticOrder S; S.init(NT, DFF, G, bid);
                  pg8::EpiF16<1> E{(h16*)(ws + WS_HID), DFF}; pg8::gemm_phase(lds, g, S, E); } PHASE_END(9)
    PHASE_BEGIN(10) { pg8::Gemm g{(const h16*)(ws + WS_HID), (const h16*)(ws + WS_W2), NT, DM, DFF}; pg8::StaticOrder S; S.init(NT, DM, G, bid);
                   pg8::EpiRes E{P.out, P.out, mod + 5 * 2048, 12288}; pg8::gemm_phase(lds, g, S, E); } PHASE_END(10)
    PHASE_BEGIN(11) final_norm_rows(P.out, P.in[20], G, bid); PHASE_END(11)
}

__global__ void __launch_bounds__(NTHR, 2) attn_simple_kernel(Args args) {
    extern __shared__ __attribute__((aligned(16))) unsigned char lds_raw[];
    attn_simple(args.p, (LAS unsigned char*)lds_raw, gridDim.x, blockIdx.x);
}

extern "C" void kernel_launch(void* const* d_in, const int* in_sizes, int n_in, void* d_out, int out_size, void* d_ws, size_t ws_size, hipStream_t stream) {
    static int grid = 0;
    if (grid == 0) {
        if (n_in != 21 || out_size != NT * DM || ws_size < WS_END) { fprintf(stderr, "kernel_launch: unexpected shapes (n_in %d out %d ws %zu need %zu)\n", n_in, out_size, ws_size, (size_t)WS_END); grid = -1; return; }
        int dev = 0, cus = 0, per_cu = 0;
        hipGetDevice(&dev); hipDeviceGetAttribute(&cus, hipDeviceAttributeMultiprocessorCount, dev);
        if (hipFuncSetAttribute((const void*)mega, hipFuncAttributeMaxDynamicSharedMemorySize, LDS_BYTES) != hipSuccess) { fprintf(stderr, "kernel_launch: hipFuncSetAttribute failed\n"); grid = -1; return; }
        if (hipOccupancyMaxActiveBlocksPerMultiprocessor(&per_cu, (const void*)mega, NTHR, LDS_BYTES) != hipSuccess || per_cu < 1) { fprintf(stderr, "kernel_launch: occupancy query says %d\n", per_cu); per_cu = 1; }
        (void)hipGetLastError();
        grid = cus * 1;
        fprintf(stderr, "kernel_launch: cus %d per_cu %d grid %d\n", cus, per_cu, grid);
    }
    if (grid < 0) return;
    if (hipMemsetAsync((char*)d_ws + WS_BAR, 0, WS_BAR_BYTES, stream) != hipSuccess) { fprintf(stderr, "kernel_launch: memset failed\n"); return; }
    Args a{};
    for (int i = 0; i < 21; ++i) a.p.in[i] = (const float*)d_in[i];
    a.p.out = (float*)d_out; a.p.ws = (unsigned char*)d_ws;
#if ONE_LAUNCH == 1
    a.ph_lo = 0; a.ph_hi = NPHASE;
    void* kargs[] = {&a};
    hipError_t e = hipLaunchCooperativeKernel((const void*)mega, dim3(grid), dim3(NTHR), kargs, LDS_BYTES, stream);
    if (e != hipSuccess) fprintf(stderr, "cooperative launch failed: %s (grid %d)\n", hipGetErrorString(e), grid);
#elif ONE_LAUNCH == 3
    {
        void* kargs[] = {&a};
        a.ph_lo = 0; a.ph_hi = 5;
        hipError_t e = hipLaunchCooperativeKernel((const void*)mega, dim3(grid), dim3(NTHR), kargs, LDS_BYTES, stream);
        if (e != hipSuccess) fprintf(stderr, "cooperative launch A failed: %s (grid %d)\n", hipGetErrorString(e), grid);
        hipLaunchKernelGGL(attn_simple_kernel, dim3(grid * 4), dim3(NTHR), 48 * 1024, stream, a);
        a.ph_lo = 6; a.ph_hi = NPHASE;
        e = hipLaunchCooperativeKernel((const void*)mega, dim3(grid), dim3(NTHR), kargs, LDS_BYTES, stream);
        if (e != hipSuccess) fprintf(stderr, "cooperative launch B failed: %s (grid %d)\n", hipGetErrorString(e), grid);
    }
#else
    for (int ph = 0; ph < NPHASE; ++ph) {
        a.ph_lo = ph; a.ph_hi = ph + 1;
        if (ph == 5) hipLaunchKernelGGL(attn_simple_kernel, dim3(grid * 4), dim3(NTHR), 48 * 1024, stream, a);
        else hipLaunchKernelGGL(mega, dim3(grid), dim3(NTHR), LDS_BYTES, stream, a);
    }
#endif
}
```

Before: 4.601 ms.

## Use bf16 for post-attention GEMMs, restage GEMM loop, lazy softmax rescale, batched V loads

The out-projection and FFN GEMMs now read bf16 weights and activations and run bf16 MFMA, with the matching epilogues and norm writers emitting bf16. This is meant to avoid fp16 overflow or range problems in the squared-ReLU hidden and to keep the same MFMA throughput. The GEMM main loop is rescheduled to load both B halves before the MMAs, with fewer waits, and a barrier aligns waves around the epilogue. The attention softmax now rescales only when the running max grows by more than a threshold, and the PV V-loads are issued as batched inline-asm transposed reads with explicit lgkmcnt waits. bf16 gives lower mantissa precision, and the threshold-based rescale changes the numerics slightly.

After: 4.338 ms. 1.06x faster.

```diff
diff --git a/kernel.hip b/kernel.hip
--- a/kernel.hip
+++ b/kernel.hip
@@ -75,8 +75,11 @@
 };
 
 __device__ __forceinline__ unsigned pk_h2(float lo, float hi) { half2v v; v.x = (h16)lo; v.y = (h16)hi; return __builtin_bit_cast(unsigned, v); }
-
-template <int ACT> struct EpiF16 {
+__device__ __forceinline__ unsigned pk_bf2(float lo, float hi) { unsigned r; asm("v_cvt_pk_bf16_f32 %0, %1, %2" : "=v"(r) : "v"(lo), "v"(hi)); return r; }
+template <bool BF> __device__ __forceinline__ unsigned pk2(float lo, float hi) { return BF ? pk_bf2(lo, hi) : pk_h2(lo, hi); }
+typedef short bfx8 __attribute__((ext_vector_type(8)));
+
+template <int ACT, bool BF = false> struct EpiF16 {
     static constexpr bool PERM = true, AFTER_DRAIN = false;
     h16* O; int ldc;
     __device__ __forceinline__ void operator()(const f32x4 (&acc)[2][2][4][2], const Unit& u, int wr, int wc, int fr, int fq) const {
@@ -90,7 +93,7 @@
                     if (ACT == 1) {
 #pragma unroll
                         for (int j = 0; j < 4; ++j) { const float a = fmaxf(v0[j], 0.f), b = fmaxf(v1[j], 0.f); v0[j] = a * a; v1[j] = b * b; } }
-                    u32x4 w; w.x = pk_h2(v0[0], v0[1]); w.y = pk_h2(v0[2], v0[3]); w.z = pk_h2(v1[0], v1[1]); w.w = pk_h2(v1[2], v1[3]);
+                    u32x4 w; w.x = pk2<BF>(v0[0], v0[1]); w.y = pk2<BF>(v0[2], v0[3]); w.z = pk2<BF>(v1[0], v1[1]); w.w = pk2<BF>(v1[2], v1[3]);
                     *(u32x4*)(rowp + bj * HALF) = w; } }
     }
 };
@@ -116,7 +119,7 @@
     }
 };
 
-template <class Epi, class Sched>
+template <bool BF16, class Epi, class Sched, bool ALIGN_EPI = true, bool SP2 = true>
 __device__ __forceinline__ void gemm_phase(LAS unsigned char* lds, const Gemm g, const Sched& S, const Epi& E) {
     const int tid = threadIdx.x, wid = __builtin_amdgcn_readfirstlane(tid >> 6), lane = tid & 63, wr = wid >> 2, wc = wid & 3, fr = lane & 15, fq = lane >> 4;
     const int K = g.K, nt = K / BK;
@@ -136,7 +139,8 @@
 #define PG8_LDA(dst, b, h) do { _Pragma("unroll") for (int m = 0; m < 4; ++m) _Pragma("unroll") for (int k = 0; k < 2; ++k) dst[m][k] = *(const LAS half8*)(lds + PG8_SA(b, h) + aoff + m * 2048 + k * 1024); } while (0)
 #define PG8_LDB(dst, b, h) do { _Pragma("unroll") for (int n = 0; n < 2; ++n) _Pragma("unroll") for (int k = 0; k < 2; ++k) dst[n][k] = *(const LAS half8*)(lds + PG8_SB(b, h) + boff + n * 2048 + k * 1024); } while (0)
 #define PG8_MMA(ai, bj, At, Bt) do { __builtin_amdgcn_s_setprio(1); _Pragma("unroll") for (int m = 0; m < 4; ++m) _Pragma("unroll") for (int n = 0; n < 2; ++n) _Pragma("unroll") for (int k = 0; k < 2; ++k) \
-        acc[ai][bj][m][n] = __builtin_amdgcn_mfma_f32_16x16x32_f16(Bt[n][k], At[m][k], acc[ai][bj][m][n], 0, 0, 0); __builtin_amdgcn_s_setprio(0); } while (0)
+        acc[ai][bj][m][n] = BF16 ? __builtin_amdgcn_mfma_f32_16x16x32_bf16(__builtin_bit_cast(bfx8, Bt[n][k]), __builtin_bit_cast(bfx8, At[m][k]), acc[ai][bj][m][n], 0, 0, 0) \
+                                 : __builtin_amdgcn_mfma_f32_16x16x32_f16(Bt[n][k], At[m][k], acc[ai][bj][m][n], 0, 0, 0); __builtin_amdgcn_s_setprio(0); } while (0)
 #define PG8_WAIT_V(n) asm volatile("s_waitcnt vmcnt(" #n ")" ::: "memory")
 #define PG8_WAIT_L(n) asm volatile("s_waitcnt lgkmcnt(" #n ")" ::: "memory")
 #define PG8_BAR __builtin_amdgcn_s_barrier()
@@ -155,11 +159,19 @@
     half8 At[4][2], B0[2][2], B1[2][2];
     const char* cA = (const char*)g.A + (size_t)cur.pm * tstep; const char* cB = (const char*)g.Bt + (size_t)cur.pn * tstep;
     S.a_ready(cur);
-    PG8_STAGE(PG8_SB(0, 0), cB, voffB); PG8_STAGE(PG8_SA(0, 0), cA, voffA); PG8_STAGE(PG8_SB(0, 1), cB + hstep, voffB); PG8_STAGE(PG8_SA(0, 1), cA + hstep, voffA);
-    if (wr == 1) PG8_BAR;
-    PG8_WAIT_V(4); PG8_BAR;
-    PG8_STAGE(PG8_SB(1, 0), cB + kstep, voffB); PG8_STAGE(PG8_SA(1, 0), cA + kstep, voffA); PG8_STAGE(PG8_SB(1, 1), cB + hstep + kstep, voffB);
-    PG8_WAIT_V(6); PG8_BAR;
+    if constexpr (SP2) {
+        PG8_STAGE(PG8_SB(0, 0), cB, voffB); PG8_STAGE(PG8_SB(0, 1), cB + hstep, voffB); PG8_STAGE(PG8_SA(0, 0), cA, voffA); PG8_STAGE(PG8_SA(0, 1), cA + hstep, voffA);
+        if (wr == 1) PG8_BAR;
+        PG8_WAIT_V(2); PG8_BAR;
+        PG8_STAGE(PG8_SB(1, 0), cB + kstep, voffB); PG8_STAGE(PG8_SA(1, 0), cA + kstep, voffA); PG8_STAGE(PG8_SB(1, 1), cB + hstep + kstep, voffB);
+        PG8_WAIT_V(6); PG8_BAR;
+    } else {
+        PG8_STAGE(PG8_SB(0, 0), cB, voffB); PG8_STAGE(PG8_SA(0, 0), cA, voffA); PG8_STAGE(PG8_SB(0, 1), cB + hstep, voffB); PG8_STAGE(PG8_SA(0, 1), cA + hstep, voffA);
+        if (wr == 1) PG8_BAR;
+        PG8_WAIT_V(4); PG8_BAR;
+        PG8_STAGE(PG8_SB(1, 0), cB + kstep, voffB); PG8_STAGE(PG8_SA(1, 0), cA + kstep, voffA); PG8_STAGE(PG8_SB(1, 1), cB + hstep + kstep, voffB);
+        PG8_WAIT_V(6); PG8_BAR;
+    }
     for (;;) {
         const bool has_next = S.next(ui + 1, nxt);
         const char* nA = has_next ? (const char*)g.A + (size_t)nxt.pm * tstep : cA; const char* nB = has_next ? (const char*)g.Bt + (size_t)nxt.pn * tstep : cB;
@@ -169,6 +181,16 @@
             const char* a2 = last ? nA : cA + (size_t)(t + 2) * kstep; const char* b2 = last ? nB : cB + (size_t)(t + 2) * kstep;
             const char* a3 = a2 + kstep; const char* b3 = b2 + kstep;
             if (last && has_next) S.a_ready(nxt);
+            if constexpr (SP2) {
+            PG8_LDB(B0, 0, 0); PG8_LDB(B1, 0, 1); PG8_SCHED; PG8_LDA(At, 0, 0); PG8_STAGE(PG8_SA(1, 1), a1 + hstep, voffA);
+            PG8_WAIT_V(8); PG8_WAIT_L(0); PG8_BAR; PG8_MMA(0, 0, At, B0); PG8_MMA(0, 1, At, B1); PG8_BAR; PG8_SCHED;
+            PG8_LDA(At, 0, 1); PG8_STAGE(PG8_SB(0, 0), b2, voffB); PG8_STAGE(PG8_SB(0, 1), b2 + hstep, voffB); PG8_STAGE(PG8_SA(0, 0), a2, voffA);
+            PG8_WAIT_V(8); PG8_WAIT_L(0); PG8_BAR; PG8_MMA(1, 0, At, B0); PG8_MMA(1, 1, At, B1); PG8_BAR; PG8_SCHED;
+            PG8_LDB(B0, 1, 0); PG8_LDB(B1, 1, 1); PG8_SCHED; PG8_LDA(At, 1, 0); PG8_STAGE(PG8_SA(0, 1), a2 + hstep, voffA);
+            PG8_WAIT_V(8); PG8_WAIT_L(0); PG8_BAR; PG8_MMA(0, 0, At, B0); PG8_MMA(0, 1, At, B1); PG8_BAR; PG8_SCHED;
+            PG8_LDA(At, 1, 1); PG8_STAGE(PG8_SB(1, 0), b3, voffB); PG8_STAGE(PG8_SB(1, 1), b3 + hstep, voffB); PG8_STAGE(PG8_SA(1, 0), a3, voffA);
+            PG8_WAIT_V(8); PG8_WAIT_L(0); PG8_BAR; PG8_MMA(1, 0, At, B0); PG8_MMA(1, 1, At, B1); PG8_BAR; PG8_SCHED;
+            } else {
             PG8_LDB(B0, 0, 0); PG8_SCHED; PG8_LDA(At, 0, 0); PG8_STAGE(PG8_SA(1, 1), a1 + hstep, voffA);
             PG8_WAIT_L(8); PG8_BAR; PG8_WAIT_L(0); PG8_MMA(0, 0, At, B0); PG8_BAR; PG8_SCHED;
             PG8_LDB(B1, 0, 1); PG8_STAGE(PG8_SB(0, 0), b2, voffB);
@@ -185,7 +207,9 @@
             PG8_BAR; PG8_WAIT_L(0); PG8_MMA(1, 0, At, B0); PG8_BAR; PG8_SCHED;
             PG8_STAGE(PG8_SB(1, 1), b3 + hstep, voffB);
             PG8_WAIT_V(6); PG8_BAR; PG8_MMA(1, 1, At, B1); PG8_BAR;
+            }
         }
+        if constexpr (ALIGN_EPI) { if (wr == 0) PG8_BAR; }
         E(acc, cur, wr, wc, fr, fq); S.done(cur);
         if (!has_next) break;
 #pragma unroll
@@ -197,9 +221,10 @@
 #pragma unroll
                     for (int n = 0; n < 2; ++n) acc[a][b][m][n] = (f32x4){0.f, 0.f, 0.f, 0.f};
         cur = nxt; cA = nA; cB = nB; ++ui;
+        if constexpr (ALIGN_EPI) { if (wr == 1) PG8_BAR; }
     }
     PG8_WAIT_V(0);
-    if (wr == 0) PG8_BAR;
+    if constexpr (!ALIGN_EPI) { if (wr == 0) PG8_BAR; }
     PG8_BAR;
 #undef PG8_SA
 #undef PG8_SB
@@ -236,7 +261,7 @@
               P0_OFF_TW2 = P0_OFF_TW1 + P0_TW1, P0_OFF_TC1K = P0_OFF_TW2 + P0_TW2, P0_OFF_TC1V = P0_OFF_TC1K + P0_TC1, P0_OFF_TC2K = P0_OFF_TC1V + P0_TC1,
               P0_OFF_TC2V = P0_OFF_TC2K + P0_TC2, P0_ITEMS = P0_OFF_TC2V + P0_TC2;
 
-__device__ __forceinline__ void transpose_tile(const float* __restrict__ W, int K, int N, int Nout, h16* __restrict__ Wt, int item, LAS float* scr, int tid) {
+__device__ __forceinline__ void transpose_tile(const float* __restrict__ W, int K, int N, int Nout, h16* __restrict__ Wt, int item, LAS float* scr, int tid, bool bf = false) {
     const int nkt = K / 64; const int kt = item % nkt, ntl = item / nkt;
     { const int c4 = tid & 63, r = tid >> 6; f32x4 v[8];
 #pragma unroll
@@ -248,10 +273,13 @@
     { const int n = tid >> 1, hf = tid & 1;
       if (ntl * 256 + n < Nout) {
 #pragma unroll
-          for (int q = 0; q < 4; ++q) { half8 o;
-#pragma unroll
-              for (int j = 0; j < 8; ++j) o[j] = (h16)scr[(32 * hf + 8 * q + j) * 260 + n];
-              *(half8*)(Wt + (size_t)(ntl * 256 + n) * K + kt * 64 + 32 * hf + 8 * q) = o; } } }
+          for (int q = 0; q < 4; ++q) { float f[8];
+#pragma unroll
+              for (int j = 0; j < 8; ++j) f[j] = scr[(32 * hf + 8 * q + j) * 260 + n];
+              u32x4 o;
+              if (bf) { o.x = pg8::pk_bf2(f[0], f[1]); o.y = pg8::pk_bf2(f[2], f[3]); o.z = pg8::pk_bf2(f[4], f[5]); o.w = pg8::pk_bf2(f[6], f[7]); }
+              else    { o.x = pg8::pk_h2(f[0], f[1]);  o.y = pg8::pk_h2(f[2], f[3]);  o.z = pg8::pk_h2(f[4], f[5]);  o.w = pg8::pk_h2(f[6], f[7]); }
+              *(u32x4*)(Wt + (size_t)(ntl * 256 + n) * K + kt * 64 + 32 * hf + 8 * q) = o; } } }
     __syncthreads();
 }
 
@@ -289,9 +317,9 @@
             if (tid < 256) ((float*)(ws + WS_B1P))[(kv * 32 + part) * 256 + tid] = scr[tid] + scr[tid + 256];
             __syncthreads();
         } else if (it < P0_OFF_TWOUT) transpose_tile(P.in[5], DM, DIN, DINP, (h16*)(ws + WS_WIN), it - P0_OFF_TWIN, scr, tid);
-        else if (it < P0_OFF_TW1)     transpose_tile(P.in[16], DM, DM, DM, (h16*)(ws + WS_WOUT), it - P0_OFF_TWOUT, scr, tid);
-        else if (it < P0_OFF_TW2)     transpose_tile(P.in[18], DM, DFF, DFF, (h16*)(ws + WS_W1), it - P0_OFF_TW1, scr, tid);
-        else if (it < P0_OFF_TC1K)    transpose_tile(P.in[19], DFF, DM, DM, (h16*)(ws + WS_W2), it - P0_OFF_TW2, scr, tid);
+        else if (it < P0_OFF_TW1)     transpose_tile(P.in[16], DM, DM, DM, (h16*)(ws + WS_WOUT), it - P0_OFF_TWOUT, scr, tid, true);
+        else if (it < P0_OFF_TW2)     transpose_tile(P.in[18], DM, DFF, DFF, (h16*)(ws + WS_W1), it - P0_OFF_TW1, scr, tid, true);
+        else if (it < P0_OFF_TC1K)    transpose_tile(P.in[19], DFF, DM, DM, (h16*)(ws + WS_W2), it - P0_OFF_TW2, scr, tid, true);
         else if (it < P0_OFF_TC1V)    transpose_tile(P.in[10], 4096, 256, 256, (h16*)(ws + WS_CW1K), it - P0_OFF_TC1K, scr, tid);
         else if (it < P0_OFF_TC2K)    transpose_tile(P.in[12], 4096, 256, 256, (h16*)(ws + WS_CW1V), it - P0_OFF_TC1V, scr, tid);
         else if (it < P0_OFF_TC2V)    transpose_tile(P.in[11], 256, 128, 128, (h16*)(ws + WS_CW2K), it - P0_OFF_TC2K, scr, tid);
@@ -299,7 +327,7 @@
     }
 }
 
-__device__ __forceinline__ void norm_mod_rows(const float* __restrict__ X, const float* __restrict__ gw, const float* __restrict__ mod, int sh_off, int sc_off,
+template <bool BF> __device__ __forceinline__ void norm_mod_rows(const float* __restrict__ X, const float* __restrict__ gw, const float* __restrict__ mod, int sh_off, int sc_off,
                                               h16* __restrict__ H, int G, int bid) {
     const int lane = threadIdx.x & 63, wave = threadIdx.x >> 6;
     for (int r = bid * 8 + wave; r < NT; r += G * 8) {
@@ -312,7 +340,7 @@
         for (int i = 0; i < 8; ++i) { const int c = 4 * (lane + 64 * i);
             const f32x4 g = *(const f32x4*)(gw + c), sh = *(const f32x4*)(mb + sh_off + c), sc = *(const f32x4*)(mb + sc_off + c);
             const f32x4 o = (v[i] * rstd) * g * (1.f + sc) + sh;
-            u32x2 w; w.x = pg8::pk_h2(o[0], o[1]); w.y = pg8::pk_h2(o[2], o[3]);
+            u32x2 w; w.x = pg8::pk2<BF>(o[0], o[1]); w.y = pg8::pk2<BF>(o[2], o[3]);
             *(u32x2*)(H + (size_t)r * DM + c) = w; }
     }
 }
@@ -368,10 +396,11 @@
         }
         ss = wave_sum(ss); const float rstd = rsqrtf(ss * (1.f / 1024.f) + EPS);
 #pragma unroll
-        for (int hf = 0; hf < 2; ++hf) { const int ch = 512 * hf + 8 * lane; half8 o;
-#pragma unroll
-            for (int j = 0; j < 8; ++j) o[j] = (h16)(y[8 * hf + j] * rstd * gcv[ch + j]);
-            *(half8*)(MIX + (size_t)r * DM + ch) = o; }
+        for (int hf = 0; hf < 2; ++hf) { const int ch = 512 * hf + 8 * lane; float f[8];
+#pragma unroll
+            for (int j = 0; j < 8; ++j) f[j] = y[8 * hf + j] * rstd * gcv[ch + j];
+            u32x4 o; o.x = pg8::pk_bf2(f[0], f[1]); o.y = pg8::pk_bf2(f[2], f[3]); o.z = pg8::pk_bf2(f[4], f[5]); o.w = pg8::pk_bf2(f[6], f[7]);
+            *(u32x4*)(MIX + (size_t)r * DM + ch) = o; }
     }
 }
 
@@ -587,27 +616,28 @@
     }
 }
 template <bool a0, bool a1> __device__ __forceinline__ void af_pv(const LAS unsigned char* vbuf, unsigned vl0, int z, const half8 (&pf)[2][2], f32x4 (&o)[2][8]) {
-    typedef short v4i16_t __attribute__((ext_vector_type(4)));
-    const LAS unsigned char* rb = vbuf + vl0;
-    s16x4 vr[2][4];
-#define AF_VLOAD(buf_, dt_) do { const LAS unsigned char* _ad = rb + (((dt_) ^ z) << 5); \
-        vr[buf_][0] = __builtin_amdgcn_ds_read_tr16_b64_v4i16((LAS v4i16_t*)_ad); vr[buf_][1] = __builtin_amdgcn_ds_read_tr16_b64_v4i16((LAS v4i16_t*)(_ad + 4096)); \
-        vr[buf_][2] = __builtin_amdgcn_ds_read_tr16_b64_v4i16((LAS v4i16_t*)(_ad + 8192)); vr[buf_][3] = __builtin_amdgcn_ds_read_tr16_b64_v4i16((LAS v4i16_t*)(_ad + 12288)); } while (0)
-    AF_VLOAD(0, 0);
-#pragma unroll
-    for (int dt = 0; dt < 8; ++dt) {
-        if (dt < 7) AF_VLOAD((dt + 1) & 1, dt + 1);
-#pragma unroll
-        for (int kp = 0; kp < 2; ++kp) {
-            const s16x4 lo = vr[dt & 1][2 * kp], hi = vr[dt & 1][2 * kp + 1];
-            s16x8 v8; v8[0] = lo[0]; v8[1] = lo[1]; v8[2] = lo[2]; v8[3] = lo[3]; v8[4] = hi[0]; v8[5] = hi[1]; v8[6] = hi[2]; v8[7] = hi[3];
-            const half8 vf = __builtin_bit_cast(half8, v8);
-            if (a0) o[0][dt] = __builtin_amdgcn_mfma_f32_16x16x32_f16(vf, pf[0][kp], o[0][dt], 0, 0, 0);
-            if (a1) o[1][dt] = __builtin_amdgcn_mfma_f32_16x16x32_f16(vf, pf[1][kp], o[1][dt], 0, 0, 0);
-        }
-        __builtin_amdgcn_sched_barrier(0);
-    }
+    const unsigned rb = (unsigned)(__UINTPTR_TYPE__)(vbuf + vl0);
+    s16x4 vr[2][8];
+#define AF_VLOAD(buf_, dt_) asm volatile("ds_read_b64_tr_b16 %0, %8\n\tds_read_b64_tr_b16 %1, %8 offset:4096\n\tds_read_b64_tr_b16 %2, %8 offset:8192\n\tds_read_b64_tr_b16 %3, %8 offset:12288\n\t" \
+        "ds_read_b64_tr_b16 %4, %9\n\tds_read_b64_tr_b16 %5, %9 offset:4096\n\tds_read_b64_tr_b16 %6, %9 offset:8192\n\tds_read_b64_tr_b16 %7, %9 offset:12288" \
+        : "=&v"(vr[buf_][0]), "=&v"(vr[buf_][1]), "=&v"(vr[buf_][2]), "=&v"(vr[buf_][3]), "=&v"(vr[buf_][4]), "=&v"(vr[buf_][5]), "=&v"(vr[buf_][6]), "=&v"(vr[buf_][7]) \
+        : "v"(rb + ((unsigned)((dt_) ^ z) << 5)), "v"(rb + ((unsigned)(((dt_) + 1) ^ z) << 5)) : "memory")
+#define AF_VWAIT(buf_, n_) asm volatile("s_waitcnt lgkmcnt(" #n_ ")" : "+v"(vr[buf_][0]), "+v"(vr[buf_][1]), "+v"(vr[buf_][2]), "+v"(vr[buf_][3]), "+v"(vr[buf_][4]), "+v"(vr[buf_][5]), "+v"(vr[buf_][6]), "+v"(vr[buf_][7]) :: "memory")
+#define AF_VMMA(buf_, dt0_) do { _Pragma("unroll") for (int dd = 0; dd < 2; ++dd) _Pragma("unroll") for (int kp = 0; kp < 2; ++kp) { \
+            const s16x4 lo = vr[buf_][4 * dd + 2 * kp], hi = vr[buf_][4 * dd + 2 * kp + 1]; \
+            s16x8 v8; v8[0] = lo[0]; v8[1] = lo[1]; v8[2] = lo[2]; v8[3] = lo[3]; v8[4] = hi[0]; v8[5] = hi[1]; v8[6] = hi[2]; v8[7] = hi[3]; \
+            const half8 vf = __builtin_bit_cast(half8, v8); \
+            if (a0) o[0][(dt0_) + dd] = __builtin_amdgcn_mfma_f32_16x16x32_f16(vf, pf[0][kp], o[0][(dt0_) + dd], 0, 0, 0); \
+            if (a1) o[1][(dt0_) + dd] = __builtin_amdgcn_mfma_f32_16x16x32_f16(vf, pf[1][kp], o[1][(dt0_) + dd], 0, 0, 0); } \
+        __builtin_amdgcn_sched_barrier(0); } while (0)
+    AF_VLOAD(0, 0); AF_VLOAD(1, 2);
+    AF_VWAIT(0, 8); AF_VMMA(0, 0); AF_VLOAD(0, 4);
+    AF_VWAIT(1, 8); AF_VMMA(1, 2); AF_VLOAD(1, 6);
+    AF_VWAIT(0, 8); AF_VMMA(0, 4);
+    AF_VWAIT(1, 0); AF_VMMA(1, 6);
+#undef AF_VMMA
 #undef AF_VLOAD
+#undef AF_VWAIT
 }
 __device__ __forceinline__ void af_maskraw(f32x4 (&s)[4], int mbase, int mstep, int fq, int hi, int lo) {
 #pragma unroll
@@ -635,17 +665,23 @@
     v = fmaxf(v, __shfl_xor(v, 16)); v = fmaxf(v, __shfl_xor(v, 32)); return v;
 }
 __device__ __forceinline__ void af_online_fast(f32x4 (&s)[4], bool colsel, float& m, float& l, f32x4 (&o)[8], half8 (&pf)[2], float SC) {
-    const float mloc = colsel ? af_rawmax(s) * SC : -1.0e30f;
-    const float mn = fmaxf(m, mloc); const float al = __builtin_amdgcn_exp2f(m - mn); m = mn;
-    const float bias = colsel ? -mn : -1.0e30f; float ps = 0.f;
+    float lm = fmaxf(fmaxf(s[0][0], s[0][1]), fmaxf(s[0][2], s[0][3]));
+#pragma unroll
+    for (int kt = 1; kt < 4; ++kt) lm = fmaxf(lm, fmaxf(fmaxf(s[kt][0], s[kt][1]), fmaxf(s[kt][2], s[kt][3])));
+    if (__ballot(colsel && (lm * SC > m + 8.f)) != 0ull) {
+        float v = lm; v = fmaxf(v, __shfl_xor(v, 16)); v = fmaxf(v, __shfl_xor(v, 32));
+        const float mloc = colsel ? v * SC : -1.0e30f;
+        const float mn = fmaxf(m, mloc); const float al = __builtin_amdgcn_exp2f(m - mn); m = mn;
+        l *= al;
+#pragma unroll
+        for (int dt = 0; dt < 8; ++dt) o[dt] *= al;
+    }
+    const float bias = colsel ? -m : -1.0e30f; float ps = 0.f;
 #pragma unroll
     for (int kt = 0; kt < 4; ++kt)
 #pragma unroll
         for (int jj = 0; jj < 4; ++jj) { const float p = __builtin_amdgcn_exp2f(__builtin_fmaf(s[kt][jj], SC, bias)); s[kt][jj] = p; ps += p; }
-    l = l * al + ps;
-    if (__ballot(al != 1.f) != 0ull) {
-#pragma unroll
-        for (int dt = 0; dt < 8; ++dt) o[dt] *= al; }
+    l += ps;
     af_pack(s, pf);
 }
 __device__ __forceinline__ float af_write(float* Y, size_t row, int colbase, const f32x4 (&o)[8], float sc, bool accumulate) {
@@ -846,7 +882,7 @@
 #pragma unroll
                     for (int dt = 0; dt < 8; ++dt) { const int ch = (4 * g2 + hh_) * 128 + 16 * dt + 4 * fq_;
                         const f32x4 v = *(const f32x4*)(Y + row * 1024 + ch); const f32x4 gv = *(const f32x4*)(gw + ch); const f32x4 ov = v * rstd * gv;
-                        u32x2 wv; wv.x = pg8::pk_h2(ov[0], ov[1]); wv.y = pg8::pk_h2(ov[2], ov[3]);
+                        u32x2 wv; wv.x = pg8::pk_bf2(ov[0], ov[1]); wv.y = pg8::pk_bf2(ov[2], ov[3]);
                         *(u32x2*)(MIX + row * DM + 1024 + ch) = wv; }
             }
         }
@@ -949,9 +985,9 @@
 #define PHASE_BEGIN(n) if (lo <= (n) && (n) < hi) {
 #define PHASE_END(n) if ((n) + 1 < hi) { if (G != 256) cg::this_grid().sync(); else xcd_barrier(xbar); } }
     PHASE_BEGIN(0) p0_prologue(P, lds, G, bid); PHASE_END(0)
-    PHASE_BEGIN(1) norm_mod_rows(P.in[0], P.in[4], mod, 0, 2048, (h16*)(ws + WS_H), G, bid); PHASE_END(1)
+    PHASE_BEGIN(1) norm_mod_rows<false>(P.in[0], P.in[4], mod, 0, 2048, (h16*)(ws + WS_H), G, bid); PHASE_END(1)
     PHASE_BEGIN(2) { pg8::Gemm g{(const h16*)(ws + WS_H), (const h16*)(ws + WS_WIN), NT, DINP, DM}; pg8::StaticOrder S; S.init(NT, DINP, G, bid);
-                  pg8::EpiF16<0> E{(h16*)(ws + WS_U), DINP}; pg8::gemm_phase(lds, g, S, E); } PHASE_END(2)
+                  pg8::EpiF16<0> E{(h16*)(ws + WS_U), DINP}; pg8::gemm_phase<false>(lds, g, S, E); } PHASE_END(2)
     PHASE_BEGIN(3) post_u_rows(P, G, bid); PHASE_END(3)
     PHASE_BEGIN(4) compress_phase(P, lds, G, bid); PHASE_END(4)
 #if FAST_ATTN
@@ -960,12 +996,12 @@
     PHASE_BEGIN(5) PHASE_END(5)
 #endif
     PHASE_BEGIN(7) { pg8::Gemm g{(const h16*)(ws + WS_H), (const h16*)(ws + WS_WOUT), NT, DM, DM}; pg8::StaticOrder S; S.init(NT, DM, G, bid);
-                  pg8::EpiRes E{P.in[0], P.out, mod + 2 * 2048, 12288}; pg8::gemm_phase(lds, g, S, E); } PHASE_END(7)
-    PHASE_BEGIN(8) norm_mod_rows(P.out, P.in[17], mod, 3 * 2048, 4 * 2048, (h16*)(ws + WS_H), G, bid); PHASE_END(8)
+                  pg8::EpiRes E{P.in[0], P.out, mod + 2 * 2048, 12288}; pg8::gemm_phase<true>(lds, g, S, E); } PHASE_END(7)
+    PHASE_BEGIN(8) norm_mod_rows<true>(P.out, P.in[17], mod, 3 * 2048, 4 * 2048, (h16*)(ws + WS_H), G, bid); PHASE_END(8)
     PHASE_BEGIN(9) { pg8::Gemm g{(const h16*)(ws + WS_H), (const h16*)(ws + WS_W1), NT, DFF, DM}; pg8::StaticOrder S; S.init(NT, DFF, G, bid);
-                  pg8::EpiF16<1> E{(h16*)(ws + WS_HID), DFF}; pg8::gemm_phase(lds, g, S, E); } PHASE_END(9)
+                  pg8::EpiF16<1, true> E{(h16*)(ws + WS_HID), DFF}; pg8::gemm_phase<true>(lds, g, S, E); } PHASE_END(9)
     PHASE_BEGIN(10) { pg8::Gemm g{(const h16*)(ws + WS_HID), (const h16*)(ws + WS_W2), NT, DM, DFF}; pg8::StaticOrder S; S.init(NT, DM, G, bid);
-                   pg8::EpiRes E{P.out, P.out, mod + 5 * 2048, 12288}; pg8::gemm_phase(lds, g, S, E); } PHASE_END(10)
+                   pg8::EpiRes E{P.out, P.out, mod + 5 * 2048, 12288}; pg8::gemm_phase<true>(lds, g, S, E); } PHASE_END(10)
     PHASE_BEGIN(11) final_norm_rows(P.out, P.in[20], G, bid); PHASE_END(11)
 }
 
```
